# Kernel tuning notes

Measured on AMD Instinct MI355X. Metric: run time of the kernel, lower is better.

## Reference

```python
"""Hybrid diffusion / flow-matching backbone: DEPTH layers of a single trunk in which every
layer splits its mixing width into two parallel head groups that read the same adaLN-modulated
RMSNorm input through ONE combined input projection:
  group A (HY_WIDTH channels): Hyena order-2 gated long convolution with bidirectional implicit
          filters applied by FFT (zero padded to 2L), gates from width-3 centred convolutions;
  group B (ATT_HEADS heads): windowed grouped-query attention (|i-j| <= WINDOW) with learned
          per-head sink logit and 2-D axial rotary over the latent grid, computed in banded blocks.
Group outputs are RMS-normalised per group, concatenated and sent through ONE output projection,
then a gated residual add; a SwiGLU FFN follows. Context tokens form an un-noised prefix that
uses the same weights (modulated by c_ctx) and reads only context tokens; latent attention
queries read their window plus all context keys in one softmax.
Inputs: x (BATCH, SEQ, D_MODEL), c (BATCH, D_MODEL), ctx (BATCH, CTX_LEN, D_MODEL), c_ctx (D_MODEL,),
per-layer weights stacked on a leading DEPTH axis.
Output: latent stream after the final RMSNorm, (BATCH, SEQ, D_MODEL).
"""
import math
import jax, jax.numpy as jnp
from jax import lax

D_MODEL = 2048
BATCH = 2
SEQ = 4096
DEPTH = 4

CTX_LEN = 256
GRID_W = 64
HY_WIDTH = 1024
ATT_HEADS = 8
KV_HEADS = 2
HEAD_DIM = 128
Q_PER_KV = ATT_HEADS // KV_HEADS
ATT_WIDTH = ATT_HEADS * HEAD_DIM
KV_WIDTH = KV_HEADS * HEAD_DIM
MIX_WIDTH = HY_WIDTH + ATT_WIDTH
IN_WIDTH = 3 * HY_WIDTH + ATT_WIDTH + 2 * KV_WIDTH
SPLITS = [3 * HY_WIDTH, 3 * HY_WIDTH + ATT_WIDTH, 3 * HY_WIDTH + ATT_WIDTH + KV_WIDTH]
HY_ORDER = 2
SHORT_CONV = 3
FILT_BANDS = 16
FILT_EMB = 1 + 2 * FILT_BANDS
FILT_HIDDEN = 64
DECAY_TARGET = 1e-2
FAST_DECAY_PCT = 0.3
SLOW_DECAY_PCT = 1.5
DECAY_MIN = math.log(DECAY_TARGET) / SLOW_DECAY_PCT
DECAY_MAX = math.log(DECAY_TARGET) / FAST_DECAY_PCT
WINDOW = 128
BLOCK = 128
ROPE_BASE = 10000.0
ROPE_PAIRS = HEAD_DIM // 4
SCALE = HEAD_DIM ** -0.5
NEG = -1e30
D_FF = -(-8 * D_MODEL // (3 * 256)) * 256
EPS = 1e-6


def rmsnorm(x, g):
    xf = x.astype(jnp.float32)
    y = xf * lax.rsqrt(jnp.mean(xf * xf, axis=-1, keepdims=True) + EPS)
    return y.astype(x.dtype) * g


def adaln(x, g, shift, scale):
    return rmsnorm(x, g) * (1.0 + scale) + shift


def short_conv(u, w, b):
    L = u.shape[1]
    pad = SHORT_CONV // 2
    up = jnp.pad(u, ((0, 0), (pad, pad), (0, 0)))
    return sum(up[:, j:j + L] * w[j] for j in range(SHORT_CONV)) + b


def hyena_filters(L, w1, b1, w2, b2, w3, freq):
    t = jnp.linspace(0.0, 1.0, L, dtype=jnp.float32)[:, None]
    w = (2.0 * math.pi / L) * jnp.arange(L, dtype=jnp.float32)[:, None]
    bands = jnp.linspace(1e-4, FILT_BANDS - 1, FILT_BANDS, dtype=jnp.float32)[None, :]
    emb = jnp.concatenate([t, jnp.cos(bands * w), -jnp.sin(bands * w)], axis=-1)
    hid = jnp.sin(freq * (emb @ w1 + b1))
    hid = jnp.sin(freq * (hid @ w2 + b2))
    h = (hid @ w3).reshape(L, HY_ORDER, 2, HY_WIDTH)
    deltas = jnp.abs(jnp.linspace(DECAY_MIN, DECAY_MAX, HY_WIDTH, dtype=jnp.float32))
    window = jnp.exp(-t * deltas)
    return h * window[:, None, None, :].astype(h.dtype)


def bidir_long_conv(z, h_fwd, h_bwd, bias):
    L = z.shape[1]
    taps = jnp.concatenate([h_fwd, jnp.zeros_like(h_fwd[:1]), h_bwd[:0:-1]], axis=0).astype(jnp.float32)
    tf = jnp.fft.rfft(taps, n=2 * L, axis=0)
    zf = jnp.fft.rfft(z.astype(jnp.float32), n=2 * L, axis=1)
    y = jnp.fft.irfft(zf * tf[None], n=2 * L, axis=1)[:, :L]
    return y.astype(z.dtype) + z * bias


def hyena_mixer(u, conv_w, conv_b, filt, filt_bias):
    u = short_conv(u, conv_w, conv_b)
    x1, x2, z = jnp.split(u, 3, axis=-1)
    for o, gate in enumerate((x1, x2)):
        z = gate * bidir_long_conv(z, filt[:, o, 0], filt[:, o, 1], filt_bias[o])
    return z


def rope_2d(x):
    L = x.shape[1]
    rows = L // GRID_W
    row = jnp.repeat(jnp.arange(rows, dtype=jnp.float32), GRID_W)
    col = jnp.tile(jnp.arange(GRID_W, dtype=jnp.float32), rows)
    inv = ROPE_BASE ** (-jnp.arange(ROPE_PAIRS, dtype=jnp.float32) / ROPE_PAIRS)

    def rot(xa, pos):
        ang = pos[:, None] * inv[None, :]
        cos = jnp.cos(ang)[None, :, None, :].astype(xa.dtype)
        sin = jnp.sin(ang)[None, :, None, :].astype(xa.dtype)
        a, b = jnp.split(xa, 2, axis=-1)
        return jnp.concatenate([a * cos - b * sin, a * sin + b * cos], axis=-1)

    half = HEAD_DIM // 2
    return jnp.concatenate([rot(x[..., :half], row), rot(x[..., half:], col)], axis=-1)


def window_attention(q, k, v, kc, vc, sink):
    B, L = q.shape[:2]
    C = kc.shape[1]
    nb = L // BLOCK
    nw = 3 * BLOCK
    qb = q.reshape(B, nb, BLOCK, KV_HEADS, Q_PER_KV, HEAD_DIM)

    def band(t):
        tp = jnp.pad(t, ((0, 0), (BLOCK, BLOCK), (0, 0), (0, 0))).reshape(B, nb + 2, BLOCK, KV_HEADS, HEAD_DIM)
        return jnp.concatenate([tp[:, :-2], tp[:, 1:-1], tp[:, 2:]], axis=2)

    kw, vw = band(k), band(v)
    s_win = jnp.einsum('bnqkgd,bnskd->bnkgqs', qb, kw).astype(jnp.float32) * SCALE
    qpos = jnp.arange(nb)[:, None, None] * BLOCK + jnp.arange(BLOCK)[None, :, None]
    kpos = jnp.arange(nb)[:, None, None] * BLOCK + jnp.arange(nw)[None, None, :] - BLOCK
    valid = (jnp.abs(kpos - qpos) <= WINDOW) & (kpos >= 0) & (kpos < L)
    s_win = jnp.where(valid[None, :, None, None], s_win, NEG)
    s_ctx = jnp.einsum('bnqkgd,bckd->bnkgqc', qb, kc).astype(jnp.float32) * SCALE
    s_sink = jnp.broadcast_to(sink.astype(jnp.float32).reshape(1, 1, KV_HEADS, Q_PER_KV, 1, 1),
                              s_win.shape[:-1] + (1,))
    p = jax.nn.softmax(jnp.concatenate([s_win, s_ctx, s_sink], axis=-1), axis=-1).astype(v.dtype)
    o = (jnp.einsum('bnkgqs,bnskd->bnqkgd', p[..., :nw], vw)
         + jnp.einsum('bnkgqc,bckd->bnqkgd', p[..., nw:nw + C], vc))
    return o.reshape(B, L, ATT_WIDTH)


def context_attention(qc, kc, vc, sink):
    B, C = qc.shape[:2]
    qg = qc.reshape(B, C, KV_HEADS, Q_PER_KV, HEAD_DIM)
    s = jnp.einsum('bqkgd,bckd->bkgqc', qg, kc).astype(jnp.float32) * SCALE
    s_sink = jnp.broadcast_to(sink.astype(jnp.float32).reshape(1, KV_HEADS, Q_PER_KV, 1, 1), s.shape[:-1] + (1,))
    p = jax.nn.softmax(jnp.concatenate([s, s_sink], axis=-1), axis=-1).astype(vc.dtype)
    o = jnp.einsum('bkgqc,bckd->bqkgd', p[..., :C], vc)
    return o.reshape(B, C, ATT_WIDTH)


def merge_groups(y_hy, y_at, g_hy, g_at, w_out):
    return jnp.concatenate([rmsnorm(y_hy, g_hy), rmsnorm(y_at, g_at)], axis=-1) @ w_out


def swiglu(h, w_gate, w_up, w_down):
    return (jax.nn.silu(h @ w_gate) * (h @ w_up)) @ w_down


def setup_inputs(seed: int = 0) -> dict:
    key = jax.random.key(seed)
    ks = jax.random.split(key, 32)

    def nrm(k, shape, s):
        return jax.random.normal(k, shape, jnp.float32) * s

    return {
        'x': nrm(ks[0], (BATCH, SEQ, D_MODEL), 1.0),
        'c': nrm(ks[1], (BATCH, D_MODEL), 1.0),
        'ctx': nrm(ks[2], (BATCH, CTX_LEN, D_MODEL), 1.0),
        'c_ctx': nrm(ks[3], (D_MODEL,), 1.0),
        'norm_mix_g': 1.0 + nrm(ks[4], (DEPTH, D_MODEL), 0.02),
        'norm_ffn_g': 1.0 + nrm(ks[5], (DEPTH, D_MODEL), 0.02),
        'w_mod': nrm(ks[6], (DEPTH, D_MODEL, 6 * D_MODEL), D_MODEL ** -0.5),
        'b_mod': nrm(ks[7], (DEPTH, 6 * D_MODEL), 0.02),
        'w_in': nrm(ks[8], (DEPTH, D_MODEL, IN_WIDTH), D_MODEL ** -0.5),
        'conv_w': nrm(ks[9], (DEPTH, SHORT_CONV, 3 * HY_WIDTH), SHORT_CONV ** -0.5),
        'conv_b': nrm(ks[10], (DEPTH, 3 * HY_WIDTH), 0.02),
        'filt_w1': nrm(ks[11], (DEPTH, FILT_EMB, FILT_HIDDEN), FILT_EMB ** -0.5),
        'filt_b1': nrm(ks[12], (DEPTH, FILT_HIDDEN), 0.1),
        'filt_w2': nrm(ks[13], (DEPTH, FILT_HIDDEN, FILT_HIDDEN), FILT_HIDDEN ** -0.5),
        'filt_b2': nrm(ks[14], (DEPTH, FILT_HIDDEN), 0.1),
        'filt_w3': nrm(ks[15], (DEPTH, FILT_HIDDEN, HY_ORDER * 2 * HY_WIDTH), 0.02),
        'filt_freq': 1.0 + nrm(ks[16], (DEPTH, FILT_HIDDEN), 0.02),
        'filt_bias': nrm(ks[17], (DEPTH, HY_ORDER, HY_WIDTH), 1.0),
        'attn_sink': nrm(ks[18], (DEPTH, ATT_HEADS), 0.5),
        'out_norm_hy': 1.0 + nrm(ks[19], (DEPTH, HY_WIDTH), 0.02),
        'out_norm_att': 1.0 + nrm(ks[20], (DEPTH, ATT_WIDTH), 0.02),
        'w_out': nrm(ks[21], (DEPTH, MIX_WIDTH, D_MODEL), MIX_WIDTH ** -0.5),
        'w_gate': nrm(ks[22], (DEPTH, D_MODEL, D_FF), D_MODEL ** -0.5),
        'w_up': nrm(ks[23], (DEPTH, D_MODEL, D_FF), D_MODEL ** -0.5),
        'w_down': nrm(ks[24], (DEPTH, D_FF, D_MODEL), D_FF ** -0.5),
        'final_g': 1.0 + nrm(ks[25], (D_MODEL,), 0.02),
    }


def reference(x, c, ctx, c_ctx, norm_mix_g, norm_ffn_g, w_mod, b_mod, w_in, conv_w, conv_b,
              filt_w1, filt_b1, filt_w2, filt_b2, filt_w3, filt_freq, filt_bias, attn_sink,
              out_norm_hy, out_norm_att, w_out, w_gate, w_up, w_down, final_g):
    B, L, _ = x.shape
    C = ctx.shape[1]
    silu_c = jax.nn.silu(c)
    silu_cc = jax.nn.silu(c_ctx)
    xc = ctx
    for i in range(DEPTH):
        last = i == DEPTH - 1
        mod = (silu_c @ w_mod[i] + b_mod[i]).reshape(B, 6, 1, D_MODEL)
        modc = (silu_cc @ w_mod[i] + b_mod[i]).reshape(6, D_MODEL)
        filt_args = (filt_w1[i], filt_b1[i], filt_w2[i], filt_b2[i], filt_w3[i], filt_freq[i])

        h = adaln(x, norm_mix_g[i], mod[:, 0], mod[:, 1])
        p_hy, q, k, v = jnp.split(h @ w_in[i], SPLITS, axis=-1)
        hc = adaln(xc, norm_mix_g[i], modc[0], modc[1])
        if last:
            kc, vc = jnp.split(hc @ w_in[i][:, SPLITS[1]:], 2, axis=-1)
        else:
            pc_hy, qc, kc, vc = jnp.split(hc @ w_in[i], SPLITS, axis=-1)
        kc = kc.reshape(B, C, KV_HEADS, HEAD_DIM)
        vc = vc.reshape(B, C, KV_HEADS, HEAD_DIM)

        q = rope_2d(q.reshape(B, L, ATT_HEADS, HEAD_DIM))
        k = rope_2d(k.reshape(B, L, KV_HEADS, HEAD_DIM))
        v = v.reshape(B, L, KV_HEADS, HEAD_DIM)
        y_at = window_attention(q, k, v, kc, vc, attn_sink[i])
        filt = hyena_filters(L, *filt_args)
        y_hy = hyena_mixer(p_hy, conv_w[i], conv_b[i], filt, filt_bias[i])
        x = x + mod[:, 2] * merge_groups(y_hy, y_at, out_norm_hy[i], out_norm_att[i], w_out[i])

        x = x + mod[:, 5] * swiglu(adaln(x, norm_ffn_g[i], mod[:, 3], mod[:, 4]), w_gate[i], w_up[i], w_down[i])

        if not last:
            filt_c = hyena_filters(C, *filt_args)
            yc_hy = hyena_mixer(pc_hy, conv_w[i], conv_b[i], filt_c, filt_bias[i])
            yc_at = context_attention(qc.reshape(B, C, ATT_HEADS, HEAD_DIM), kc, vc, attn_sink[i])
            xc = xc + modc[2] * merge_groups(yc_hy, yc_at, out_norm_hy[i], out_norm_att[i], w_out[i])
            xc = xc + modc[5] * swiglu(adaln(xc, norm_ffn_g[i], modc[3], modc[4]), w_gate[i], w_up[i], w_down[i])
    return rmsnorm(x, final_g)
```

## Files before the change

### kernel.hip

```cpp
#include <hip/hip_runtime.h>
#include <cstdint>
#include <cstdio>
#define LAS __attribute__((address_space(3)))
#define GAS __attribute__((address_space(1)))
#define MK_LANE_ASM(l) asm volatile("v_mbcnt_lo_u32_b32 %0, -1, 0\n\tv_mbcnt_hi_u32_b32 %0, -1, %0" : "=v"(l))
namespace pg8 {
#define PG8_LAS __attribute__((address_space(3)))
typedef unsigned short bf16_t;
typedef short bf16x8 __attribute__((ext_vector_type(8)));
typedef float f32x4 __attribute__((ext_vector_type(4)));
typedef unsigned u32x4 __attribute__((ext_vector_type(4)));
constexpr int BM = 256, BK = 64, HALF = 128, HTB = HALF * BK * 2  , STAGE_BYTES = 8 * HTB, NXCD = 8, WGM = 8;

__host__ __device__ __forceinline__ int lds_byte(int r, int c) { const int st = (r >> 4) * 2 + (c >> 5), rr = r & 15, cc = c & 31, ob = rr * 64 + cc * 2; return st * 1024 + (ob ^ (((ob >> 9) & 1) << 5)); }
__host__ __device__ __forceinline__ void stage_rc(int b, int& R, int& C) { const int st = b / 1024, sb = b % 1024, swz = sb ^ (((sb >> 9) & 1) << 5); R = (st >> 1) * 16 + swz / 64; C = (st & 1) * 32 + (swz % 64) / 2; }
__host__ __device__ __forceinline__ int perm32(int rho) { const int n = rho >> 4, i = rho & 15; return 8 * (i >> 2) + 4 * n + (i & 3); }

struct Unit { int pm, pn; };
struct Gemm { const bf16_t* A; const bf16_t* Bt; int M, N, K, lda, ldb; };

struct StaticOrder {
    int nM, nN, nwg, G, c;
    __host__ __device__ void init(int M, int N, int G_, int c_) { nM = M / BM; nN = N / BM; nwg = nM * nN; G = G_; c = c_; }
    __host__ __device__ bool next(int i, Unit& u) const {
        const long L = (long)i * G + c; if (L >= nwg) return false;
        int wgid = (int)L; { const int q = nwg / NXCD, r = nwg % NXCD, xcd = wgid % NXCD, off = wgid / NXCD; wgid = (xcd < r ? xcd * (q + 1) : r * (q + 1) + (xcd - r) * q) + off; }
        const int nig = WGM * nN, gid = wgid / nig, fm = gid * WGM, gsz = (nM - fm) < WGM ? (nM - fm) : WGM;
        u.pm = fm + ((wgid % nig) % gsz); u.pn = (wgid % nig) / gsz; return true;
    }
    __device__ __forceinline__ void a_ready(const Unit&) const {}
    __device__ __forceinline__ void done(const Unit&) const {}
};

template <class Epi, class Sched, bool ALIGN_EPI = false, bool SP2 = false>
__device__ __forceinline__ void gemm_phase(PG8_LAS unsigned char* lds, const Gemm g, const Sched& S, const Epi& E, const int wave_s) {
    int lane_; MK_LANE_ASM(lane_); int wv_ = wave_s; asm volatile("" : "+s"(wv_)); const int wid = wv_, lane = lane_, tid = wid * 64 + lane, wr = wid >> 2, wc = wid & 3, fr = lane & 15, fq = lane >> 4;
    const int K = g.K, nt = K / BK;
    unsigned voffA[2], voffB[2];
#pragma unroll
    for (int i = 0; i < 2; ++i) { int R, C; stage_rc(tid * 16 + i * 8192, R, C); const int Rb = Epi::PERM ? ((R & ~31) + perm32(R & 31)) : R;
        voffA[i] = (unsigned)(R * g.lda + C) * 2u; voffB[i] = (unsigned)(Rb * g.ldb + C) * 2u; }
    const size_t kstep = (size_t)(BK * 2);
    const size_t hstepA = (size_t)HALF * g.lda * 2, hstepB = (size_t)HALF * g.ldb * 2;
    const size_t tstepA = 2 * hstepA, tstepB = 2 * hstepB;
    const unsigned ldsw = (unsigned)wid * 1024u;
    const int aoff = lds_byte(wr * 64 + fr, fq * 8), boff = lds_byte(wc * 32 + fr, fq * 8);
#define PG8_SA(b, h) (((b) * 2 + (h)) * HTB)
#define PG8_SB(b, h) ((4 + (b) * 2 + (h)) * HTB)
#define PG8_STAGE(bufoff, gbase, voff) do { _Pragma("unroll") for (int _i = 0; _i < 2; ++_i) \
        __builtin_amdgcn_global_load_lds((const unsigned*)((const char*)(gbase) + (voff)[_i]), (PG8_LAS unsigned*)(lds + (bufoff) + ldsw + _i * 8192), 16, 0, 0); } while (0)
#define PG8_LDA(dst, b, h) do { _Pragma("unroll") for (int m = 0; m < 4; ++m) _Pragma("unroll") for (int k = 0; k < 2; ++k) dst[m][k] = *(const PG8_LAS bf16x8*)(lds + PG8_SA(b, h) + aoff + m * 2048 + k * 1024); } while (0)
#define PG8_LDB(dst, b, h) do { _Pragma("unroll") for (int n = 0; n < 2; ++n) _Pragma("unroll") for (int k = 0; k < 2; ++k) dst[n][k] = *(const PG8_LAS bf16x8*)(lds + PG8_SB(b, h) + boff + n * 2048 + k * 1024); } while (0)
#define PG8_MMA(ai, bj, At, Bt) do { __builtin_amdgcn_s_setprio(1); _Pragma("unroll") for (int m = 0; m < 4; ++m) _Pragma("unroll") for (int n = 0; n < 2; ++n) _Pragma("unroll") for (int k = 0; k < 2; ++k) \
        acc[ai][bj][m][n] = __builtin_amdgcn_mfma_f32_16x16x32_bf16(Bt[n][k], At[m][k], acc[ai][bj][m][n], 0, 0, 0); __builtin_amdgcn_s_setprio(0); } while (0)
#define PG8_WAIT_V(n) asm volatile("s_waitcnt vmcnt(" #n ")" ::: "memory")
#define PG8_WAIT_L(n) asm volatile("s_waitcnt lgkmcnt(" #n ")" ::: "memory")
#define PG8_BAR __builtin_amdgcn_s_barrier()
#define PG8_SCHED __builtin_amdgcn_sched_barrier(0)
    Unit cur, nxt; int ui = 0;
    (void)S.next(0, cur);
    f32x4 acc[2][2][4][2];
#pragma unroll
    for (int a = 0; a < 2; ++a)
#pragma unroll
        for (int b = 0; b < 2; ++b)
#pragma unroll
            for (int m = 0; m < 4; ++m)
#pragma unroll
                for (int n = 0; n < 2; ++n) acc[a][b][m][n] = (f32x4){0.f, 0.f, 0.f, 0.f};
    bf16x8 At[4][2], B0[2][2], B1[2][2];
    const char* cA = (const char*)g.A + (size_t)cur.pm * tstepA; const char* cB = (const char*)g.Bt + (size_t)cur.pn * tstepB;
    S.a_ready(cur);
    if constexpr (SP2) {
        PG8_STAGE(PG8_SB(0, 0), cB, voffB); PG8_STAGE(PG8_SB(0, 1), cB + hstepB, voffB); PG8_STAGE(PG8_SA(0, 0), cA, voffA); PG8_STAGE(PG8_SA(0, 1), cA + hstepA, voffA);
        if (wr == 1) PG8_BAR;
        PG8_WAIT_V(2); PG8_BAR;
        PG8_STAGE(PG8_SB(1, 0), cB + kstep, voffB); PG8_STAGE(PG8_SA(1, 0), cA + kstep, voffA); PG8_STAGE(PG8_SB(1, 1), cB + hstepB + kstep, voffB);
        PG8_WAIT_V(6); PG8_BAR;
    } else {
        PG8_STAGE(PG8_SB(0, 0), cB, voffB); PG8_STAGE(PG8_SA(0, 0), cA, voffA); PG8_STAGE(PG8_SB(0, 1), cB + hstepB, voffB); PG8_STAGE(PG8_SA(0, 1), cA + hstepA, voffA);
        if (wr == 1) PG8_BAR;
        PG8_WAIT_V(4); PG8_BAR;
        PG8_STAGE(PG8_SB(1, 0), cB + kstep, voffB); PG8_STAGE(PG8_SA(1, 0), cA + kstep, voffA); PG8_STAGE(PG8_SB(1, 1), cB + hstepB + kstep, voffB);
        PG8_WAIT_V(6); PG8_BAR;
    }
    for (;;) {
        const bool has_next = S.next(ui + 1, nxt);
        const char* nA = has_next ? (const char*)g.A + (size_t)nxt.pm * tstepA : cA; const char* nB = has_next ? (const char*)g.Bt + (size_t)nxt.pn * tstepB : cB;
        for (int t = 0; t < nt; t += 2) {
            const bool last = (t == nt - 2);
            const char* a1 = cA + (size_t)(t + 1) * kstep;
            const char* a2 = last ? nA : cA + (size_t)(t + 2) * kstep; const char* b2 = last ? nB : cB + (size_t)(t + 2) * kstep;
            const char* a3 = a2 + kstep; const char* b3 = b2 + kstep;
            if (last && has_next) S.a_ready(nxt);
            if constexpr (SP2) {
            PG8_LDB(B0, 0, 0); PG8_LDB(B1, 0, 1); PG8_SCHED; PG8_LDA(At, 0, 0); PG8_STAGE(PG8_SA(1, 1), a1 + hstepA, voffA);
            PG8_WAIT_V(8); PG8_WAIT_L(0); PG8_BAR; PG8_MMA(0, 0, At, B0); PG8_MMA(0, 1, At, B1); PG8_BAR; PG8_SCHED;
            PG8_LDA(At, 0, 1); PG8_STAGE(PG8_SB(0, 0), b2, voffB); PG8_STAGE(PG8_SB(0, 1), b2 + hstepB, voffB); PG8_STAGE(PG8_SA(0, 0), a2, voffA);
            PG8_WAIT_V(8); PG8_WAIT_L(0); PG8_BAR; PG8_MMA(1, 0, At, B0); PG8_MMA(1, 1, At, B1); PG8_BAR; PG8_SCHED;
            PG8_LDB(B0, 1, 0); PG8_LDB(B1, 1, 1); PG8_SCHED; PG8_LDA(At, 1, 0); PG8_STAGE(PG8_SA(0, 1), a2 + hstepA, voffA);
            PG8_WAIT_V(8); PG8_WAIT_L(0); PG8_BAR; PG8_MMA(0, 0, At, B0); PG8_MMA(0, 1, At, B1); PG8_BAR; PG8_SCHED;
            PG8_LDA(At, 1, 1); PG8_STAGE(PG8_SB(1, 0), b3, voffB); PG8_STAGE(PG8_SB(1, 1), b3 + hstepB, voffB); PG8_STAGE(PG8_SA(1, 0), a3, voffA);
            PG8_WAIT_V(8); PG8_WAIT_L(0); PG8_BAR; PG8_MMA(1, 0, At, B0); PG8_MMA(1, 1, At, B1); PG8_BAR; PG8_SCHED;
            } else {
            PG8_LDB(B0, 0, 0); PG8_SCHED; PG8_LDA(At, 0, 0); PG8_STAGE(PG8_SA(1, 1), a1 + hstepA, voffA);
            PG8_WAIT_L(8); PG8_BAR; PG8_WAIT_L(0); PG8_MMA(0, 0, At, B0); PG8_BAR; PG8_SCHED;
            PG8_LDB(B1, 0, 1); PG8_STAGE(PG8_SB(0, 0), b2, voffB);
            PG8_BAR; PG8_WAIT_L(0); PG8_MMA(0, 1, At, B1); PG8_BAR;
            PG8_LDA(At, 0, 1); PG8_STAGE(PG8_SA(0, 0), a2, voffA);
            PG8_BAR; PG8_WAIT_L(0); PG8_MMA(1, 0, At, B0); PG8_BAR; PG8_SCHED;
            PG8_STAGE(PG8_SB(0, 1), b2 + hstepB, voffB);
            PG8_WAIT_V(6); PG8_BAR; PG8_MMA(1, 1, At, B1); PG8_BAR;
            PG8_LDB(B0, 1, 0); PG8_SCHED; PG8_LDA(At, 1, 0); PG8_STAGE(PG8_SA(0, 1), a2 + hstepA, voffA);
            PG8_WAIT_L(8); PG8_BAR; PG8_WAIT_L(0); PG8_MMA(0, 0, At, B0); PG8_BAR; PG8_SCHED;
            PG8_LDB(B1, 1, 1); PG8_STAGE(PG8_SB(1, 0), b3, voffB);
            PG8_BAR; PG8_WAIT_L(0); PG8_MMA(0, 1, At, B1); PG8_BAR;
            PG8_LDA(At, 1, 1); PG8_STAGE(PG8_SA(1, 0), a3, voffA);
            PG8_BAR; PG8_WAIT_L(0); PG8_MMA(1, 0, At, B0); PG8_BAR; PG8_SCHED;
            PG8_STAGE(PG8_SB(1, 1), b3 + hstepB, voffB);
            PG8_WAIT_V(6); PG8_BAR; PG8_MMA(1, 1, At, B1); PG8_BAR;
            }
        }
        if constexpr (ALIGN_EPI) { if (wr == 0) PG8_BAR; }
        if constexpr (!Epi::AFTER_DRAIN) { E(acc, cur, wr, wc, fr, fq); S.done(cur); }
        if (!has_next) break;
#pragma unroll
        for (int a = 0; a < 2; ++a)
#pragma unroll
            for (int b = 0; b < 2; ++b)
#pragma unroll
                for (int m = 0; m < 4; ++m)
#pragma unroll
                    for (int n = 0; n < 2; ++n) acc[a][b][m][n] = (f32x4){0.f, 0.f, 0.f, 0.f};
        cur = nxt; cA = nA; cB = nB; ++ui;
        if constexpr (ALIGN_EPI) { if (wr == 1) PG8_BAR; }
    }
    PG8_WAIT_V(0);
    if constexpr (!ALIGN_EPI) { if (wr == 0) PG8_BAR; }
    PG8_BAR;
    if constexpr (Epi::AFTER_DRAIN) { E.fused(acc, cur, wr, wc, fr, fq, lds, wid, lane); S.done(cur); }
#undef PG8_SA
#undef PG8_SB
#undef PG8_STAGE
#undef PG8_LDA
#undef PG8_LDB
#undef PG8_MMA
#undef PG8_WAIT_V
#undef PG8_WAIT_L
#undef PG8_BAR
#undef PG8_SCHED
}
}

#define XB_TMO      128
#define XB_XCNT(j)  (256  + 64 * (j))
#define XB_XSUB(j)  (1280 + 64 * (j))
#define XB_XGEN(j)  (2304 + 64 * (j))
#define XB_TOP      3328
#define XB_TOPGEN   3392
#define XCD_BAR_WORDS 3456
#define XB_SPIN_CAP (1u << 18)

__device__ __forceinline__ unsigned xb_ld(unsigned* p)              { return __hip_atomic_load(p, __ATOMIC_RELAXED, __HIP_MEMORY_SCOPE_AGENT); }
__device__ __forceinline__ unsigned xb_add(unsigned* p, unsigned v) { return __hip_atomic_fetch_add(p, v, __ATOMIC_RELAXED, __HIP_MEMORY_SCOPE_AGENT); }
__device__ __forceinline__ unsigned xb_xcc_id() { return (unsigned)__builtin_amdgcn_s_getreg((3 << 11) | 20) & 0xFu; }
#define XB_SPIN(cond, bar) do { unsigned _sp = 0; while (cond) { __builtin_amdgcn_s_sleep(1); \
    if ((++_sp & 255u) == 0u) { if (xb_ld(&(bar)[XB_TMO])) break; if (_sp > XB_SPIN_CAP) { atomicAdd(&(bar)[XB_TMO], 1u); break; } } } } while (0)

struct XcdBarrier {
    unsigned* bar; unsigned x;
    volatile LAS unsigned* st;
};

__device__ __forceinline__ XcdBarrier xcd_barrier_post(unsigned* bar, volatile LAS unsigned* st) {
    XcdBarrier b; b.bar = bar; b.x = xb_xcc_id(); b.st = st;
    if (threadIdx.x == 0) (void)xb_add(&bar[XB_XCNT(b.x)], 1u);
    return b;
}
__device__ __forceinline__ void xcd_barrier_complete(unsigned* bar, unsigned x, unsigned& nloc, unsigned& nx) {
    const unsigned G = gridDim.x * gridDim.y * gridDim.z;
    unsigned sum, cnt, mine, sp = 0u;
    for (;;) {
        sum = 0u; cnt = 0u; mine = 0u;
#pragma unroll
        for (unsigned j = 0; j < 16; ++j) { const unsigned c = xb_ld(&bar[XB_XCNT(j)]); sum += c; cnt += (c > 0u) ? 1u : 0u; mine = (j == x) ? c : mine; }
        if (sum == G) break;
        __builtin_amdgcn_s_sleep(1);
        if ((++sp & 255u) == 0u) { if (xb_ld(&bar[XB_TMO])) break; if (sp > XB_SPIN_CAP) { atomicAdd(&bar[XB_TMO], 1u); break; } }
    }
    nloc = mine > 0u ? mine : 1u; nx = cnt > 0u ? cnt : 1u;
}

__device__ __forceinline__ void xcd_barrier(const XcdBarrier& b, const int wave_s) {
    int xb_lane_; MK_LANE_ASM(xb_lane_); const bool xb_t0 = (wave_s == 0) && (xb_lane_ == 0);
    asm volatile("s_waitcnt vmcnt(0)" ::: "memory");
    __syncthreads();
    if (xb_t0) {
        unsigned* bar = b.bar;
        __builtin_amdgcn_s_waitcnt(0);
        unsigned nloc = b.st[0], nx = b.st[1];
        if (nloc == 0u) { xcd_barrier_complete(bar, b.x, nloc, nx); b.st[0] = nloc; b.st[1] = nx; }
        const unsigned old = xb_add(&bar[XB_XSUB(b.x)], 1u);
        const unsigned gen = old / nloc;
        if (old + 1u == (gen + 1u) * nloc) {
            __builtin_amdgcn_fence(__ATOMIC_RELEASE, "agent");
            asm volatile("s_waitcnt vmcnt(0)" ::: "memory");
            const unsigned og = xb_add(&bar[XB_TOP], 1u);
            const unsigned tg = og / nx;
            if (og + 1u == (tg + 1u) * nx) xb_add(&bar[XB_TOPGEN], 1u);
            else XB_SPIN(xb_ld(&bar[XB_TOPGEN]) == tg, bar);
            __builtin_amdgcn_fence(__ATOMIC_ACQUIRE, "agent");
            xb_add(&bar[XB_XGEN(b.x)], 1u);
            asm volatile("s_waitcnt vmcnt(0)" ::: "memory");
        } else {
            XB_SPIN(xb_ld(&bar[XB_XGEN(b.x)]) == gen, bar);
            __builtin_amdgcn_fence(__ATOMIC_ACQUIRE, "agent");
            asm volatile("s_waitcnt vmcnt(0)" ::: "memory");
        }
    }
    __syncthreads();
}


namespace mk {
using pg8::bf16_t; using pg8::f32x4; using pg8::Unit; using pg8::BM; using pg8::HALF;
typedef unsigned u32x4 __attribute__((ext_vector_type(4)));
typedef unsigned u32x2 __attribute__((ext_vector_type(2)));
typedef float f32x2 __attribute__((ext_vector_type(2)));

constexpr int D = 2048, BATCH = 2, SEQ = 4096, DEPTH = 4, CTX = 256;
constexpr int HY = 1024, NH = 8, NKV = 2, HD = 128, ATTW = 1024, KVW = 256;
constexpr int INW = 4608, FF = 5632, GU = 2 * FF, FH = 64, FE = 33;
constexpr int ML = BATCH * SEQ, MC = BATCH * CTX, MT = ML + MC;
constexpr float EPS = 1e-6f;
constexpr float LOG2E = 1.4426950408889634f;
constexpr float QSCALE = 0.08838834764831845f * LOG2E;
constexpr int WINDOW = 128;
constexpr int NWAVES = 8, NTHR = 512;
constexpr int MOD_KC = 8;

constexpr size_t al(size_t x) { return (x + 255) & ~(size_t)255; }
constexpr size_t WS_CTL = 0, CTL_BYTES = 1u << 20;
constexpr size_t WS_X = CTL_BYTES;
constexpr size_t WS_AN = WS_X + al((size_t)MT * D * 4);
constexpr size_t WS_SSQ = WS_AN + al((size_t)MT * D * 2);
constexpr size_t WS_PHY = WS_SSQ + al((size_t)MT * 32 * 4);
constexpr size_t WS_Q = WS_PHY + al((size_t)3 * HY * MT * 2);
constexpr size_t WS_K = WS_Q + al((size_t)MT * ATTW * 2);
constexpr size_t WS_V = WS_K + al((size_t)MT * KVW * 2);
constexpr size_t WS_YM = WS_V + al((size_t)MT * KVW * 2);
constexpr size_t WS_SSHY = WS_YM + al((size_t)MT * D * 2);
constexpr size_t WS_HB = WS_SSHY + al((size_t)HY * MT * 4);
constexpr size_t WS_MODP = WS_HB + al((size_t)MT * FF * 2);
constexpr size_t WS_MOD = WS_MODP + al((size_t)MOD_KC * DEPTH * 3 * 6 * D * 4);
constexpr size_t WS_GMV = WS_MOD + al((size_t)DEPTH * 3 * 6 * D * 4);
constexpr size_t WS_SHWIN = WS_GMV + al((size_t)DEPTH * 2 * 3 * D * 4);
constexpr size_t WS_SHWGU = WS_SHWIN + al((size_t)DEPTH * 3 * INW * 4);
constexpr size_t WS_HIDL = WS_SHWGU + al((size_t)DEPTH * 3 * GU * 4);
constexpr size_t WS_HIDC = WS_HIDL + al((size_t)DEPTH * SEQ * FH * 4);
constexpr size_t WS_ROPE = WS_HIDC + al((size_t)DEPTH * CTX * FH * 4);
constexpr size_t WS_FLT = WS_ROPE + al((size_t)64 * 32 * 2 * 4);
constexpr size_t WS_FLTC = WS_FLT + al((size_t)DEPTH * 4 * HY * SEQ * 4);
constexpr size_t WS_WIN = WS_FLTC + al((size_t)DEPTH * 4 * HY * CTX * 4);
constexpr size_t WS_WOUT = WS_WIN + al((size_t)DEPTH * INW * D * 2);
constexpr size_t WS_WGU = WS_WOUT + al((size_t)DEPTH * D * D * 2);
constexpr size_t WS_WD = WS_WGU + al((size_t)DEPTH * GU * D * 2);
constexpr size_t WS_END = WS_WD + al((size_t)DEPTH * D * FF * 2);
constexpr int CW_BAR = 4096;

constexpr int RING_BYTES = 135168  , MISC_OFF = RING_BYTES + 320, LDS_BYTES = RING_BYTES + 4096;

__device__ __forceinline__ unsigned f2bf(float f) { unsigned u = __builtin_bit_cast(unsigned, f); return (u + 0x7fffu + ((u >> 16) & 1u)) >> 16; }
__device__ __forceinline__ unsigned pk2(float lo, float hi) { return f2bf(lo) | (f2bf(hi) << 16); }
__device__ __forceinline__ float bf_lo(unsigned w) { return __builtin_bit_cast(float, w << 16); }
__device__ __forceinline__ float bf_hi(unsigned w) { return __builtin_bit_cast(float, w & 0xffff0000u); }
__device__ __forceinline__ float bf1(bf16_t b) { return __builtin_bit_cast(float, (unsigned)b << 16); }
__device__ __forceinline__ float wave_sum(float v) {
#pragma unroll
    for (int o = 1; o < 64; o <<= 1) v += __shfl_xor(v, o);
    return v;
}
__device__ __forceinline__ float wave_max(float v) {
#pragma unroll
    for (int o = 1; o < 64; o <<= 1) v = fmaxf(v, __shfl_xor(v, o));
    return v;
}
__device__ __forceinline__ int vec_of_panel(int pm) { return pm < 16 ? 0 : (pm < 32 ? 1 : 2); }
__device__ __forceinline__ int vec_of_row(int row) { return row < SEQ ? 0 : (row < ML ? 1 : 2); }
__host__ __device__ __forceinline__ int qk_dim(int j) { const int wc = j >> 5, fq = (j >> 3) & 3, n = (j >> 2) & 1, e = j & 3, idx = wc * 16 + fq * 4 + e; return (idx < 32 ? idx : idx + 32) + 32 * n; }

#define FRESH_IDS int lane_; MK_LANE_ASM(lane_); int wv_ = wave_s; asm volatile("" : "+s"(wv_)); const int lane = lane_, wave = wv_, tid = wv_ * 64 + lane_; (void)lane; (void)wave; (void)tid
struct Params {
    const float* in[26];
    float* out;
    unsigned char* ws;
    int ph_lo, ph_hi;
};
typedef __attribute__((address_space(4))) const Params* KP;
#define FRESH_KP KP Pp; { unsigned long long ki_ = (unsigned long long)__builtin_amdgcn_kernarg_segment_ptr(); asm volatile("" : "+s"(ki_)); Pp = (KP)ki_; }

__device__ __forceinline__ void load_rstd8(const float* ssq, int row0, int fq, float (&rs)[2][4]) {
#pragma unroll
    for (int ai = 0; ai < 2; ++ai)
#pragma unroll
        for (int m = 0; m < 4; ++m) {
            const int row = row0 + ai * HALF + m * 16;
            const f32x4 a = *(const f32x4*)(ssq + ((size_t)(2 * fq) * MT + row) * 4), b = *(const f32x4*)(ssq + ((size_t)(2 * fq + 1) * MT + row) * 4);
            float s = ((a[0] + a[1]) + (a[2] + a[3])) + ((b[0] + b[1]) + (b[2] + b[3]));
            s += __shfl_xor(s, 16); s += __shfl_xor(s, 32);
            rs[ai][m] = 1.0f / sqrtf(s * (1.0f / D) + EPS);
        }
}

struct EpiIn {
    static constexpr bool PERM = true, AFTER_DRAIN = false;
    const float* ssq; const float* shw;
    bf16_t* PHY; bf16_t* Q; bf16_t* Kb; bf16_t* Vb; const float* rope;
    __device__ __forceinline__ void operator()(const f32x4 (&acc)[2][2][4][2], const Unit& u, int wr, int wc, int fr_, int fq_) const {
        int fr = fr_, fq = fq_; asm volatile("" : "+v"(fr), "+v"(fq));
        const int row0 = u.pm * BM + wr * 64 + fr, v = vec_of_panel(u.pm);
        float rs[2][4]; load_rstd8(ssq, row0, fq, rs);
        const int cpos = wc * 32 + 8 * fq;
        const int colb = u.pn * BM + cpos;
        f32x4 sh[2][2];
#pragma unroll
        for (int bj = 0; bj < 2; ++bj)
#pragma unroll
            for (int n = 0; n < 2; ++n) sh[bj][n] = *(const f32x4*)(shw + (size_t)v * INW + colb + bj * HALF + 4 * n);
        if (u.pn < 12) {
#pragma unroll
            for (int ai = 0; ai < 2; ++ai)
#pragma unroll
                for (int m = 0; m < 4; ++m) { const int row = row0 + ai * HALF + m * 16; const float r = rs[ai][m];
#pragma unroll
                    for (int bj = 0; bj < 2; ++bj)
#pragma unroll
                        for (int n = 0; n < 2; ++n) { const f32x4 x = acc[ai][bj][m][n] * r + sh[bj][n];
                            u32x2 w; w.x = pk2(x[0], x[1]); w.y = pk2(x[2], x[3]);
                            const int cg = (colb + bj * HALF) / 4 + n;
                            *(u32x2*)(PHY + ((size_t)cg * MT + row) * 4) = w; } }
        } else if (u.pn < 17) {
            const bool isq = u.pn < 16, latent = u.pm < 32;
            const int axis = wc >> 1, p0 = (wc * 16 + fq * 4) & 31;
            const float qs = isq ? QSCALE : 1.0f;
#pragma unroll
            for (int ai = 0; ai < 2; ++ai)
#pragma unroll
                for (int m = 0; m < 4; ++m) { const int row = row0 + ai * HALF + m * 16; const float r = rs[ai][m];
                    const int l = row & (SEQ - 1), pos = axis ? (l & 63) : (l >> 6);
                    f32x4 t0 = (f32x4){1.f, 0.f, 1.f, 0.f}, t1 = t0;
                    if (latent) { const f32x4* tp = (const f32x4*)(rope + ((size_t)pos * 32 + p0) * 2); t0 = tp[0]; t1 = tp[1]; }
                    const float cs[4] = {t0[0], t0[2], t1[0], t1[2]}, sn[4] = {t0[1], t0[3], t1[1], t1[3]};
#pragma unroll
                    for (int bj = 0; bj < 2; ++bj) { const f32x4 a = acc[ai][bj][m][0] * r + sh[bj][0], b = acc[ai][bj][m][1] * r + sh[bj][1];
                        float ra[4], rb[4];
#pragma unroll
                        for (int e = 0; e < 4; ++e) { ra[e] = (a[e] * cs[e] - b[e] * sn[e]) * qs; rb[e] = (a[e] * sn[e] + b[e] * cs[e]) * qs; }
                        u32x4 w; w.x = pk2(ra[0], ra[1]); w.y = pk2(ra[2], ra[3]); w.z = pk2(rb[0], rb[1]); w.w = pk2(rb[2], rb[3]);
                        bf16_t* dst = isq ? Q + (size_t)row * ATTW + (u.pn - 12) * BM + bj * HALF + cpos : Kb + (size_t)row * KVW + bj * HALF + cpos;
                        *(u32x4*)dst = w; } }
        } else {
#pragma unroll
            for (int ai = 0; ai < 2; ++ai)
#pragma unroll
                for (int m = 0; m < 4; ++m) { const int row = row0 + ai * HALF + m * 16; const float r = rs[ai][m];
#pragma unroll
                    for (int bj = 0; bj < 2; ++bj) { const f32x4 a = acc[ai][bj][m][0] * r + sh[bj][0], b = acc[ai][bj][m][1] * r + sh[bj][1];
                        u32x4 w; w.x = pk2(a[0], a[1]); w.y = pk2(a[2], a[3]); w.z = pk2(b[0], b[1]); w.w = pk2(b[2], b[3]);
                        *(u32x4*)(Vb + (size_t)row * KVW + bj * HALF + cpos) = w; } }
        }
    }
};

struct EpiOutA {
    static constexpr bool PERM = true, AFTER_DRAIN = false;
    float* X; const float* gate;
    const float* sshy;
    __device__ __forceinline__ void operator()(const f32x4 (&acc)[2][2][4][2], const Unit& u, int wr, int wc, int fr_, int fq_) const {
        int fr = fr_, fq = fq_; asm volatile("" : "+v"(fr), "+v"(fq));
        const int row0 = u.pm * BM + wr * 64 + fr, v = vec_of_panel(u.pm);
        const int colb = u.pn * BM + wc * 32 + 8 * fq;
        f32x4 gt[2][2];
#pragma unroll
        for (int bj = 0; bj < 2; ++bj)
#pragma unroll
            for (int n = 0; n < 2; ++n) gt[bj][n] = *(const f32x4*)(gate + (size_t)v * 6 * D + colb + bj * HALF + 4 * n);
#pragma unroll
        for (int ai = 0; ai < 2; ++ai)
#pragma unroll
            for (int m = 0; m < 4; ++m) { const int row = row0 + ai * HALF + m * 16;
                const float r = 1.0f / sqrtf(sshy[row] * (1.0f / HY) + EPS);
                float* xr = X + (size_t)row * D + colb;
#pragma unroll
                for (int bj = 0; bj < 2; ++bj)
#pragma unroll
                    for (int n = 0; n < 2; ++n) { f32x4* px = (f32x4*)(xr + bj * HALF + 4 * n); *px = *px + gt[bj][n] * (acc[ai][bj][m][n] * r); } }
    }
};

struct EpiResid {
    static constexpr bool PERM = true, AFTER_DRAIN = false;
    float* X; const float* gate; const float* gnext  ; bf16_t* AN; float* ssq;
    __device__ __forceinline__ void operator()(const f32x4 (&acc)[2][2][4][2], const Unit& u, int wr, int wc, int fr_, int fq_) const {
        int fr = fr_, fq = fq_; asm volatile("" : "+v"(fr), "+v"(fq));
        const int row0 = u.pm * BM + wr * 64 + fr, v = vec_of_panel(u.pm);
        const int colb = u.pn * BM + wc * 32 + 8 * fq;
        f32x4 gt[2][2], gn[2][2];
#pragma unroll
        for (int bj = 0; bj < 2; ++bj)
#pragma unroll
            for (int n = 0; n < 2; ++n) { gt[bj][n] = *(const f32x4*)(gate + (size_t)v * 6 * D + colb + bj * HALF + 4 * n);
                gn[bj][n] = gnext ? *(const f32x4*)(gnext + (size_t)v * D + colb + bj * HALF + 4 * n) : (f32x4){0.f, 0.f, 0.f, 0.f}; }
#pragma unroll
        for (int ai = 0; ai < 2; ++ai)
#pragma unroll
            for (int m = 0; m < 4; ++m) { const int row = row0 + ai * HALF + m * 16;
                float* xr = X + (size_t)row * D + colb; float s = 0.f;
#pragma unroll
                for (int bj = 0; bj < 2; ++bj) { f32x4 x[2];
#pragma unroll
                    for (int n = 0; n < 2; ++n) { f32x4* px = (f32x4*)(xr + bj * HALF + 4 * n); x[n] = *px + gt[bj][n] * acc[ai][bj][m][n]; *px = x[n];
                        s += (x[n][0] * x[n][0] + x[n][1] * x[n][1]) + (x[n][2] * x[n][2] + x[n][3] * x[n][3]); }
                    if (gnext) { const f32x4 a = x[0] * gn[bj][0], b = x[1] * gn[bj][1];
                        u32x4 w; w.x = pk2(a[0], a[1]); w.y = pk2(a[2], a[3]); w.z = pk2(b[0], b[1]); w.w = pk2(b[2], b[3]);
                        *(u32x4*)(AN + (size_t)row * D + colb + bj * HALF) = w; } }
                s += __shfl_xor(s, 16); s += __shfl_xor(s, 32);
                if (fq == 0) ssq[((size_t)u.pn * MT + row) * 4 + wc] = s; }
    }
};

struct EpiGU {
    static constexpr bool PERM = true, AFTER_DRAIN = false;
    const float* ssq; const float* shw;
    bf16_t* HB;
    __device__ __forceinline__ void operator()(const f32x4 (&acc)[2][2][4][2], const Unit& u, int wr, int wc, int fr_, int fq_) const {
        int fr = fr_, fq = fq_; asm volatile("" : "+v"(fr), "+v"(fq));
        const int row0 = u.pm * BM + wr * 64 + fr, v = vec_of_panel(u.pm);
        float rs[2][4]; load_rstd8(ssq, row0, fq, rs);
        const int colb = u.pn * BM + wc * 32 + 8 * fq;
        f32x4 sh[2][2];
#pragma unroll
        for (int bj = 0; bj < 2; ++bj)
#pragma unroll
            for (int n = 0; n < 2; ++n) sh[bj][n] = *(const f32x4*)(shw + (size_t)v * GU + colb + bj * HALF + 4 * n);
#pragma unroll
        for (int ai = 0; ai < 2; ++ai)
#pragma unroll
            for (int m = 0; m < 4; ++m) { const int row = row0 + ai * HALF + m * 16; const float r = rs[ai][m];
#pragma unroll
                for (int bj = 0; bj < 2; ++bj) { const f32x4 g = acc[ai][bj][m][0] * r + sh[bj][0], up = acc[ai][bj][m][1] * r + sh[bj][1];
                    float h[4];
#pragma unroll
                    for (int e = 0; e < 4; ++e) h[e] = g[e] * __builtin_amdgcn_rcpf(1.0f + __builtin_amdgcn_exp2f(-g[e] * LOG2E)) * up[e];
                    u32x2 w; w.x = pk2(h[0], h[1]); w.y = pk2(h[2], h[3]);
                    const int ff = (colb + bj * HALF) >> 1;
                    *(u32x2*)(HB + (size_t)row * FF + ff) = w; } }
    }
};

template <class RowMap>
__device__ __forceinline__ void transpose_item(const float* W, int K, int N, bf16_t* WT, LAS float* scr, int item, int lane, const RowMap& rm) {
    const int nblk = N / 32, kb = item / nblk, nb = item % nblk, k0 = 64 * kb, n0 = 32 * nb;
#pragma unroll 8
    for (int i = 0; i < 32; ++i) { const int kk = 2 * i + (lane >> 5); scr[kk * 33 + (lane & 31)] = W[(size_t)(k0 + kk) * N + n0 + (lane & 31)]; }
    asm volatile("s_waitcnt lgkmcnt(0)" ::: "memory");
    const int c = lane & 7;
#pragma unroll
    for (int j = 0; j < 4; ++j) { const int n = (lane >> 3) + 8 * j; const LAS float* s = scr + (8 * c) * 33 + n;
        u32x4 o; o.x = pk2(s[0 * 33], s[1 * 33]); o.y = pk2(s[2 * 33], s[3 * 33]); o.z = pk2(s[4 * 33], s[5 * 33]); o.w = pk2(s[6 * 33], s[7 * 33]);
        *(u32x4*)(WT + (size_t)rm(n0 + n) * K + k0 + 8 * c) = o; }
    asm volatile("s_waitcnt lgkmcnt(0)" ::: "memory");
}
struct MapId { __device__ __forceinline__ int operator()(int n) const { return n; } };
struct MapIn { __device__ __forceinline__ int operator()(int n) const {
    if (n < 3 * HY || n >= 3 * HY + ATTW + KVW) return n;
    const int h0 = (n - 3 * HY) & ~127, d = (n - 3 * HY) & 127;
    const int nn = (d >> 5) & 1, base = d - 32 * nn, idx = base < 32 ? base : base - 32, wc = idx >> 4, fq = (idx >> 2) & 3, e = idx & 3;
    return 3 * HY + h0 + 32 * wc + 8 * fq + 4 * nn + e; } };
struct MapGU { int up; __device__ __forceinline__ int operator()(int n) const { return (n >> 2) * 8 + up * 4 + (n & 3); } };

__device__ __forceinline__ float silu_acc(float v) { return v / (1.f + expf(-v)); }

__device__ __forceinline__ void p0a(LAS unsigned char* lds, int G, const int wave_s) {
    FRESH_IDS; FRESH_KP;
    unsigned char* ws = Pp->ws;
    const int gw = blockIdx.x * NWAVES + wave, NGW = G * NWAVES;
    const int gt = blockIdx.x * NTHR + tid, NGT = G * NTHR;
    { const f32x4* xs = (const f32x4*)Pp->in[0]; const f32x4* cs = (const f32x4*)Pp->in[2]; f32x4* X = (f32x4*)(ws + WS_X);
      const int nl = ML * D / 4, nt = MT * D / 4;
      for (int i = gt; i < nt; i += NGT) X[i] = i < nl ? xs[i] : cs[i - nl]; }
    { float* rope = (float*)(ws + WS_ROPE);
      for (int i = gt; i < 64 * 32; i += NGT) { const int pos = i >> 5, p = i & 31; const float inv = powf(10000.f, -(float)p / 32.f); const float ang = (float)pos * inv; rope[2 * i] = cosf(ang); rope[2 * i + 1] = sinf(ang); }
    }
    LAS float* SV = (LAS float*)(lds + 98304);
    for (int i = tid; i < 3 * D; i += NTHR) SV[i] = silu_acc(i < 2 * D ? Pp->in[1][i] : Pp->in[3][i - 2 * D]);
    __syncthreads();
    { float* MODP = (float*)(ws + WS_MODP);
      constexpr int KCH = D / MOD_KC, NCH = 6 * D / 256, NIT = DEPTH * NCH * MOD_KC;
      for (int it = gw; it < NIT; it += NGW) {
          const int kc = it % MOD_KC, nc = (it / MOD_KC) % NCH, layer = it / (MOD_KC * NCH);
          const float* W = Pp->in[6] + (size_t)layer * D * 6 * D + (size_t)(kc * KCH) * 6 * D + nc * 256 + lane * 4;
          f32x4 a0 = {0.f, 0.f, 0.f, 0.f}, a1 = a0, a2 = a0;
#pragma unroll 8
          for (int k = 0; k < KCH; ++k) { const f32x4 w = *(const f32x4*)(W + (size_t)k * 6 * D); const int kk = kc * KCH + k;
              a0 += w * SV[kk]; a1 += w * SV[D + kk]; a2 += w * SV[2 * D + kk]; }
          float* o = MODP + ((size_t)(kc * DEPTH + layer) * 3) * 6 * D + nc * 256 + lane * 4;
          *(f32x4*)o = a0; *(f32x4*)(o + 6 * D) = a1; *(f32x4*)(o + 12 * D) = a2; } }
    { for (int it = gw; it < DEPTH * (SEQ + CTX); it += NGW) {
          const int layer = it / (SEQ + CTX), r = it % (SEQ + CTX); const bool isc = r >= SEQ; const int l = isc ? r - SEQ : r, L = isc ? CTX : SEQ;
          const float* w1 = Pp->in[11] + (size_t)layer * FE * FH; const float* b1 = Pp->in[12] + layer * FH; const float* w2 = Pp->in[13] + (size_t)layer * FH * FH; const float* b2 = Pp->in[14] + layer * FH; const float* fr = Pp->in[16] + layer * FH;
          float emb = 0.f;
          if (lane < FE) { const float t = (float)l / (float)(L - 1); const float w = (2.0f * 3.14159265358979323846f / (float)L) * (float)l;
              if (lane == 0) emb = t; else { const int bi = (lane - 1) & 15; const float band = 1e-4f + (float)bi * ((15.0f - 1e-4f) / 15.0f); emb = lane <= 16 ? cosf(band * w) : -sinf(band * w); } }
          float a = b1[lane];
          for (int j = 0; j < FE; ++j) a += __shfl(emb, j) * w1[j * FH + lane];
          const float h1 = sinf(fr[lane] * a);
          float c = b2[lane];
          for (int j = 0; j < FH; ++j) c += __shfl(h1, j) * w2[j * FH + lane];
          float* dst = isc ? (float*)(ws + WS_HIDC) + ((size_t)layer * CTX + l) * FH : (float*)(ws + WS_HIDL) + ((size_t)layer * SEQ + l) * FH;
          dst[lane] = sinf(fr[lane] * c); } }
    { LAS float* scr = (LAS float*)(lds + wave * 8704);
      constexpr int I_IN = (D / 64) * (INW / 32), I_OUT = (D / 64) * (D / 32), I_G = (D / 64) * (FF / 32), I_D = (FF / 64) * (D / 32);
      constexpr int PER = I_IN + I_OUT + 2 * I_G + I_D;
      for (int it = gw; it < DEPTH * PER; it += NGW) {
          const int layer = it / PER; int r = it % PER;
          if (r < I_IN) { transpose_item(Pp->in[8] + (size_t)layer * D * INW, D, INW, (bf16_t*)(ws + WS_WIN) + (size_t)layer * INW * D, scr, r, lane, MapIn{}); continue; } r -= I_IN;
          if (r < I_OUT) { transpose_item(Pp->in[21] + (size_t)layer * D * D, D, D, (bf16_t*)(ws + WS_WOUT) + (size_t)layer * D * D, scr, r, lane, MapId{}); continue; } r -= I_OUT;
          if (r < I_G) { transpose_item(Pp->in[22] + (size_t)layer * D * FF, D, FF, (bf16_t*)(ws + WS_WGU) + (size_t)layer * GU * D, scr, r, lane, MapGU{0}); continue; } r -= I_G;
          if (r < I_G) { transpose_item(Pp->in[23] + (size_t)layer * D * FF, D, FF, (bf16_t*)(ws + WS_WGU) + (size_t)layer * GU * D, scr, r, lane, MapGU{1}); continue; } r -= I_G;
          transpose_item(Pp->in[24] + (size_t)layer * FF * D, FF, D, (bf16_t*)(ws + WS_WD) + (size_t)layer * D * FF, scr, r, lane, MapId{}); } }
}

__device__ __forceinline__ void p0b(int G, const int wave_s) {
    FRESH_IDS; FRESH_KP;
    unsigned char* ws = Pp->ws; const int gt = blockIdx.x * NTHR + tid, NGT = G * NTHR;
    const float* MODP = (const float*)(ws + WS_MODP); float* MOD = (float*)(ws + WS_MOD);
    constexpr int NTOT = DEPTH * 3 * 6 * D;
    for (int i = gt; i < NTOT; i += NGT) { const int layer = i / (3 * 6 * D), n = i % (6 * D); float s = Pp->in[7][(size_t)layer * 6 * D + n];
#pragma unroll
        for (int kc = 0; kc < MOD_KC; ++kc) { const int rest = i % (3 * 6 * D); s += MODP[((size_t)(kc * DEPTH + layer) * 3) * 6 * D + rest]; }
        MOD[i] = s; }
}

__device__ __forceinline__ void p0c(LAS unsigned char* lds, int G, const int wave_s) {
    FRESH_IDS; FRESH_KP;
    unsigned char* ws = Pp->ws;
    const int gw = blockIdx.x * NWAVES + wave, NGW = G * NWAVES;
    const int gt = blockIdx.x * NTHR + tid, NGT = G * NTHR;
    const float* MOD = (const float*)(ws + WS_MOD);
    { float* GMV = (float*)(ws + WS_GMV);
      for (int i = gt; i < DEPTH * 2 * 3 * D; i += NGT) { const int c = i % D, v = (i / D) % 3, which = (i / (3 * D)) % 2, layer = i / (6 * D);
          const float g = which ? Pp->in[5][layer * D + c] : Pp->in[4][layer * D + c];
          GMV[i] = g * (1.0f + MOD[((size_t)layer * 3 + v) * 6 * D + (which ? 4 : 1) * D + c]); } }
    { constexpr int PER = (INW + GU) / 32;
      for (int it = gw; it < DEPTH * PER; it += NGW) { const int layer = it / PER, r0 = (it % PER) * 32; const bool isin = r0 < INW;
          const bf16_t* wbase = isin ? (const bf16_t*)(ws + WS_WIN) + ((size_t)layer * INW + r0) * D : (const bf16_t*)(ws + WS_WGU) + ((size_t)layer * GU + (r0 - INW)) * D;
          const float* sh = MOD + (size_t)layer * 3 * 6 * D + (isin ? 0 : 3) * D;
          float k0 = 0.f, k1 = 0.f, k2 = 0.f;
#pragma nounroll
          for (int rr = 0; rr < 32; ++rr) { const bf16_t* wrow = wbase + (size_t)rr * D;
              float a0 = 0.f, a1 = 0.f, a2 = 0.f;
#pragma unroll
              for (int j = 0; j < 4; ++j) { const int k = lane * 8 + 512 * j; const u32x4 w = *(const u32x4*)(wrow + k);
                  const float wf[8] = {bf_lo(w.x), bf_hi(w.x), bf_lo(w.y), bf_hi(w.y), bf_lo(w.z), bf_hi(w.z), bf_lo(w.w), bf_hi(w.w)};
#pragma unroll
                  for (int e = 0; e < 8; ++e) { a0 += wf[e] * sh[k + e]; a1 += wf[e] * sh[6 * D + k + e]; a2 += wf[e] * sh[12 * D + k + e]; } }
              a0 = wave_sum(a0); a1 = wave_sum(a1); a2 = wave_sum(a2);
              if (lane == rr) { k0 = a0; k1 = a1; k2 = a2; } }
          if (lane < 32) { float* o = isin ? (float*)(ws + WS_SHWIN) + (size_t)layer * 3 * INW + r0 + lane : (float*)(ws + WS_SHWGU) + (size_t)layer * 3 * GU + (r0 - INW) + lane;
              const int st = isin ? INW : GU; o[0] = k0; o[st] = k1; o[2 * st] = k2; } } }
    { const float* X = (const float*)(ws + WS_X); bf16_t* AN = (bf16_t*)(ws + WS_AN); float* SSQ = (float*)(ws + WS_SSQ);
      for (int row = gw; row < MT; row += NGW) { const int v = vec_of_row(row); const float* xr = X + (size_t)row * D; float s = 0.f;
#pragma unroll
          for (int j = 0; j < 4; ++j) { const int c = lane * 8 + 512 * j; const f32x4 a = *(const f32x4*)(xr + c), b = *(const f32x4*)(xr + c + 4);
              s += (a[0] * a[0] + a[1] * a[1]) + (a[2] * a[2] + a[3] * a[3]) + (b[0] * b[0] + b[1] * b[1]) + (b[2] * b[2] + b[3] * b[3]);
              float gm[8];
#pragma unroll
              for (int e = 0; e < 8; ++e) gm[e] = Pp->in[4][c + e] * (1.0f + MOD[(size_t)v * 6 * D + 1 * D + c + e]);
              u32x4 w; w.x = pk2(a[0] * gm[0], a[1] * gm[1]); w.y = pk2(a[2] * gm[2], a[3] * gm[3]); w.z = pk2(b[0] * gm[4], b[1] * gm[5]); w.w = pk2(b[2] * gm[6], b[3] * gm[7]);
              *(u32x4*)(AN + (size_t)row * D + c) = w; }
          s = wave_sum(s);
          if (lane < 32) SSQ[((size_t)(lane >> 2) * MT + row) * 4 + (lane & 3)] = lane == 0 ? s : 0.f; } }
    { constexpr int CB = HY / 8, IT_L = (SEQ / 512) * CB, IT_C = CB, PER = IT_L + IT_C;
      for (int it = blockIdx.x; it < DEPTH * PER; it += G) {
          const int layer = it / PER; int r = it % PER; const bool isc = r >= IT_L; if (isc) r -= IT_L;
          const int cb = r % CB, lb = r / CB, c0 = cb * 8, L = isc ? CTX : SEQ, l = lb * 512 + tid;
          const float* w3 = Pp->in[15] + (size_t)layer * FH * 4096 + c0;
          if (l < L) {
              const float* hp = (isc ? (const float*)(ws + WS_HIDC) + ((size_t)layer * CTX + l) * FH : (const float*)(ws + WS_HIDL) + ((size_t)layer * SEQ + l) * FH);
              float acc[4][8];
#pragma unroll
              for (int od = 0; od < 4; ++od)
#pragma unroll
                  for (int e = 0; e < 8; ++e) acc[od][e] = 0.f;
#pragma nounroll
              for (int k4 = 0; k4 < 16; ++k4) { const f32x4 h4 = *(const f32x4*)(hp + 4 * k4);
#pragma unroll
                  for (int kk = 0; kk < 4; ++kk) { const float* wk = w3 + (size_t)(4 * k4 + kk) * 4096;
#pragma unroll
                      for (int od = 0; od < 4; ++od)
#pragma unroll
                          for (int e = 0; e < 8; ++e) acc[od][e] += h4[kk] * wk[od * 1024 + e]; } }
              const float t = (float)l / (float)(L - 1);
              f32x2* tf = isc ? (f32x2*)(ws + WS_FLTC) + (size_t)layer * HY * CTX : (f32x2*)(ws + WS_FLT) + (size_t)layer * HY * SEQ;
              f32x2* tb = isc ? (f32x2*)(ws + WS_FLTC) + (size_t)(DEPTH + layer) * HY * CTX : (f32x2*)(ws + WS_FLT) + (size_t)(DEPTH + layer) * HY * SEQ;
#pragma unroll
              for (int e = 0; e < 8; ++e) { const int c = c0 + e;
                  const float dmin = -3.0701134573253945f, dmax = -15.350567286626973f;
                  const float delta = fabsf(dmin + (float)c * ((dmax - dmin) / 1023.f));
                  const float wdw = expf(-t * delta);
                  tf[(size_t)c * L + l] = (f32x2){acc[0][e] * wdw, acc[2][e] * wdw};
                  tb[(size_t)c * L + l] = l == 0 ? (f32x2){0.f, 0.f} : (f32x2){acc[1][e] * wdw, acc[3][e] * wdw}; }
          } } }
}

__device__ __forceinline__ void attn_simple(LAS unsigned char* lds, int layer, int G, int nrows, const int wave_s) {
    FRESH_IDS; FRESH_KP;
    unsigned char* ws = Pp->ws;
    const bf16_t* Q = (const bf16_t*)(ws + WS_Q); const bf16_t* Kb = (const bf16_t*)(ws + WS_K); const bf16_t* Vb = (const bf16_t*)(ws + WS_V);
    bf16_t* YM = (bf16_t*)(ws + WS_YM);
    LAS float* qs = (LAS float*)lds + wave * HD;
    LAS float* ps = (LAS float*)(lds + 4096) + wave * 640;
    LAS float* red = (LAS float*)(lds + 4096 + 8 * 640 * 4);
    const int h = wave, kv = h >> 2;
    const float sk = Pp->in[18][layer * NH + h] * LOG2E;
    const float* gat = Pp->in[20] + layer * ATTW; const float* ghy = Pp->in[19] + layer * HY; const float* ZT = (const float*)(ws + WS_SSHY);
    for (int row = blockIdx.x; row < nrows; row += G) {
        { const unsigned w = *(const unsigned*)(Q + (size_t)row * ATTW + h * HD + 2 * lane); qs[2 * lane] = bf_lo(w); qs[2 * lane + 1] = bf_hi(w); }
        int b, j0 = 0, nwin = 0;
        if (row < ML) { b = row / SEQ; const int l = row % SEQ; j0 = l - WINDOW < 0 ? 0 : l - WINDOW; const int j1 = l + WINDOW > SEQ - 1 ? SEQ - 1 : l + WINDOW; nwin = j1 - j0 + 1; }
        else b = (row - ML) / CTX;
        const int nk = nwin + CTX;
        float mx = -3.0e38f;
        for (int j = lane; j < nk; j += 64) {
            const int krow = j < nwin ? b * SEQ + j0 + j : ML + b * CTX + (j - nwin);
            const bf16_t* kr = Kb + (size_t)krow * KVW + kv * HD;
            float s = 0.f;
#pragma unroll
            for (int d = 0; d < HD; d += 8) { const u32x4 w = *(const u32x4*)(kr + d);
                s += qs[d] * bf_lo(w.x) + qs[d + 1] * bf_hi(w.x) + qs[d + 2] * bf_lo(w.y) + qs[d + 3] * bf_hi(w.y) + qs[d + 4] * bf_lo(w.z) + qs[d + 5] * bf_hi(w.z) + qs[d + 6] * bf_lo(w.w) + qs[d + 7] * bf_hi(w.w); }
            ps[j] = s; mx = fmaxf(mx, s);
        }
        mx = fmaxf(wave_max(mx), sk);
        float sum = 0.f;
        for (int j = lane; j < nk; j += 64) { const float e = __builtin_amdgcn_exp2f(ps[j] - mx); ps[j] = e; sum += e; }
        sum = wave_sum(sum) + __builtin_amdgcn_exp2f(sk - mx);
        float o0 = 0.f, o1 = 0.f;
        for (int j = 0; j < nk; ++j) {
            const int krow = j < nwin ? b * SEQ + j0 + j : ML + b * CTX + (j - nwin);
            const unsigned w = *(const unsigned*)(Vb + (size_t)krow * KVW + kv * HD + 2 * lane);
            const float pj = ps[j]; o0 += pj * bf_lo(w); o1 += pj * bf_hi(w);
        }
        const float inv = 1.f / sum; o0 *= inv; o1 *= inv;
        const float part = wave_sum(o0 * o0 + o1 * o1);
        const float z0 = ZT[(size_t)(2 * tid) * MT + row], z1 = ZT[(size_t)(2 * tid + 1) * MT + row];
        const float parth = wave_sum(z0 * z0 + z1 * z1);
        __syncthreads();
        if (lane == 0) { red[wave] = part; red[8 + wave] = parth; }
        __syncthreads();
        float tot = 0.f, toth = 0.f;
#pragma unroll
        for (int i = 0; i < 8; ++i) { tot += red[i]; toth += red[8 + i]; }
        const float r = 1.0f / sqrtf(tot * (1.0f / ATTW) + EPS), rh = 1.0f / sqrtf(toth * (1.0f / HY) + EPS);
        const int c = h * HD + 2 * lane;
        *(unsigned*)(YM + (size_t)row * D + HY + c) = pk2(o0 * r * gat[c], o1 * r * gat[c + 1]);
        *(unsigned*)(YM + (size_t)row * D + 2 * tid) = pk2(z0 * rh * ghy[2 * tid], z1 * rh * ghy[2 * tid + 1]);
    }
    __syncthreads();
}

__device__ __forceinline__ float phy_at(const bf16_t* PHY, int row, int ch) { return bf1(PHY[((size_t)(ch >> 2) * MT + row) * 4 + (ch & 3)]); }
__device__ __forceinline__ float sconv(const bf16_t* PHY, const float* cw, const float* cb, int row, int ch, int l, int L) {
    float a = cb[ch] + cw[3 * HY + ch] * phy_at(PHY, row, ch);
    if (l > 0) a += cw[ch] * phy_at(PHY, row - 1, ch);
    if (l < L - 1) a += cw[2 * 3 * HY + ch] * phy_at(PHY, row + 1, ch);
    return a;
}
template <int L>
__device__ __forceinline__ void hyena_direct(LAS unsigned char* lds, int layer, int G, int row_base, const int wave_s) {
    FRESH_IDS; FRESH_KP;
    unsigned char* ws = Pp->ws;
    constexpr int TPB = L < NTHR ? L : NTHR, NI = L / TPB;
    const bf16_t* PHY = (const bf16_t*)(ws + WS_PHY); float* ZT = (float*)(ws + WS_SSHY);
    const f32x2* TF = L == SEQ ? (const f32x2*)(ws + WS_FLT) + (size_t)layer * HY * SEQ : (const f32x2*)(ws + WS_FLTC) + (size_t)layer * HY * CTX;
    const f32x2* TB = L == SEQ ? (const f32x2*)(ws + WS_FLT) + (size_t)(DEPTH + layer) * HY * SEQ : (const f32x2*)(ws + WS_FLTC) + (size_t)(DEPTH + layer) * HY * CTX;
    const float* cw = Pp->in[9] + (size_t)layer * 3 * 3 * HY; const float* cb = Pp->in[10] + (size_t)layer * 3 * HY;
    const float* fbias = Pp->in[17] + (size_t)layer * 2 * HY;
    LAS float* G0 = (LAS float*)lds; LAS float* G1 = G0 + 2 * L; LAS float* z = G1 + 2 * L;
    for (int it = blockIdx.x; it < HY * BATCH; it += G) {
        const int c = it % HY, seq = it / HY, row0 = row_base + seq * L;
        __syncthreads();
#pragma nounroll
        for (int d = tid; d < L; d += NTHR) {
            { const f32x2 f = TF[(size_t)c * L + d]; G0[L - 1 + d] = f.x; G1[L - 1 + d] = f.y; }
            if (d > 0) { const f32x2 bk = TB[(size_t)c * L + d]; G0[L - 1 - d] = bk.x; G1[L - 1 - d] = bk.y; }
            z[d] = sconv(PHY, cw, cb, row0 + d, 2 * HY + c, d, L);
        }
        __syncthreads();
#pragma unroll
        for (int o = 0; o < 2; ++o) {
            LAS float* Gg = o ? G1 : G0;
            float acc[NI], zn[NI];
#pragma unroll
            for (int i = 0; i < NI; ++i) acc[i] = 0.f;
            if (tid < TPB) {
                for (int s = 0; s < L; ++s) { const float zs = z[s];
#pragma unroll
                    for (int i = 0; i < NI; ++i) acc[i] += zs * Gg[tid + TPB * i - s + L - 1]; }
                const float fb = fbias[o * HY + c];
#pragma nounroll
                for (int i = 0; i < NI; ++i) { const int t = tid + TPB * i; zn[i] = sconv(PHY, cw, cb, row0 + t, o * HY + c, t, L) * (acc[i] + fb * z[t]); }
            }
            __syncthreads();
            if (tid < TPB) {
#pragma unroll
                for (int i = 0; i < NI; ++i) z[tid + TPB * i] = zn[i];
            }
            __syncthreads();
        }
        if (tid < TPB) {
#pragma unroll
            for (int i = 0; i < NI; ++i) { const int t = tid + TPB * i; ZT[(size_t)c * MT + row0 + t] = z[t]; } }
    }
    __syncthreads();
}

constexpr int FN = 8192, FPAD = FN + FN / 32;
__device__ __forceinline__ int fpad(int p) { return p + (p >> 5); }
__device__ __forceinline__ f32x2 cmul(f32x2 a, f32x2 b) { return (f32x2){a.x * b.x - a.y * b.y, a.x * b.y + a.y * b.x}; }
__device__ __forceinline__ f32x2 cmulc(f32x2 a, f32x2 b) { return (f32x2){a.x * b.x + a.y * b.y, a.y * b.x - a.x * b.y}; }
template <bool INV> __device__ __forceinline__ f32x2 cmul_tw(f32x2 a, f32x2 w) { return INV ? cmulc(a, w) : cmul(a, w); }
template <bool INV> __device__ __forceinline__ void dft4(f32x2& x0, f32x2& x1, f32x2& x2, f32x2& x3) {
    const f32x2 t0 = x0 + x2, t1 = x0 - x2, t2 = x1 + x3, t3 = x1 - x3;
    const f32x2 jt3 = INV ? (f32x2){-t3.y, t3.x} : (f32x2){t3.y, -t3.x};
    x0 = t0 + t2; x2 = t0 - t2; x1 = t1 + jt3; x3 = t1 - jt3;
}
template <bool INV> __device__ __forceinline__ void dft16(f32x2 (&x)[16]) {
    constexpr float C1 = 0.92387953251128674f, S1 = 0.38268343236508977f, C2 = 0.70710678118654752f;
#pragma unroll
    for (int b = 0; b < 4; ++b) dft4<INV>(x[b], x[4 + b], x[8 + b], x[12 + b]);
    const f32x2 w1 = {C1, -S1}, w2 = {C2, -C2}, w3 = {S1, -C1}, w4 = {0.f, -1.f}, w6 = {-C2, -C2}, w9 = {-C1, S1};
    x[4 * 1 + 1] = cmul_tw<INV>(x[5], w1); x[4 * 1 + 2] = cmul_tw<INV>(x[6], w2); x[4 * 1 + 3] = cmul_tw<INV>(x[7], w3);
    x[4 * 2 + 1] = cmul_tw<INV>(x[9], w2); x[4 * 2 + 2] = cmul_tw<INV>(x[10], w4); x[4 * 2 + 3] = cmul_tw<INV>(x[11], w6);
    x[4 * 3 + 1] = cmul_tw<INV>(x[13], w3); x[4 * 3 + 2] = cmul_tw<INV>(x[14], w6); x[4 * 3 + 3] = cmul_tw<INV>(x[15], w9);
#pragma unroll
    for (int c = 0; c < 4; ++c) dft4<INV>(x[4 * c], x[4 * c + 1], x[4 * c + 2], x[4 * c + 3]);
    f32x2 y[16];
#pragma unroll
    for (int k = 0; k < 16; ++k) y[k] = x[4 * (k & 3) + (k >> 2)];
#pragma unroll
    for (int k = 0; k < 16; ++k) x[k] = y[k];
}
template <bool INV> __device__ __forceinline__ void dft32(f32x2 (&x)[32]) {
    constexpr float CS[16] = {1.f, 0.98078528040323043f, 0.92387953251128674f, 0.83146961230254524f, 0.70710678118654752f, 0.55557023301960218f, 0.38268343236508977f, 0.19509032201612825f,
                              0.f, -0.19509032201612825f, -0.38268343236508977f, -0.55557023301960218f, -0.70710678118654752f, -0.83146961230254524f, -0.92387953251128674f, -0.98078528040323043f};
    constexpr float SN[16] = {0.f, 0.19509032201612825f, 0.38268343236508977f, 0.55557023301960218f, 0.70710678118654752f, 0.83146961230254524f, 0.92387953251128674f, 0.98078528040323043f,
                              1.f, 0.98078528040323043f, 0.92387953251128674f, 0.83146961230254524f, 0.70710678118654752f, 0.55557023301960218f, 0.38268343236508977f, 0.19509032201612825f};
    f32x2 a[16], b[16];
#pragma unroll
    for (int j = 0; j < 16; ++j) { a[j] = x[j] + x[j + 16]; const f32x2 d = x[j] - x[j + 16]; b[j] = cmul_tw<INV>(d, (f32x2){CS[j], -SN[j]}); }
    dft16<INV>(a); dft16<INV>(b);
#pragma unroll
    for (int k = 0; k < 16; ++k) { x[2 * k] = a[k]; x[2 * k + 1] = b[k]; }
}
__device__ __forceinline__ void tw_powers(f32x2 w1, f32x2 (&w)[16]) {
    w[1] = w1; w[2] = cmul(w1, w1); w[3] = cmul(w[2], w1); w[4] = cmul(w[2], w[2]); w[5] = cmul(w[4], w1); w[6] = cmul(w[3], w[3]); w[7] = cmul(w[4], w[3]);
    w[8] = cmul(w[4], w[4]); w[9] = cmul(w[8], w1); w[10] = cmul(w[5], w[5]); w[11] = cmul(w[8], w[3]); w[12] = cmul(w[6], w[6]); w[13] = cmul(w[8], w[5]); w[14] = cmul(w[7], w[7]); w[15] = cmul(w[8], w[7]);
}
__device__ __forceinline__ f32x2 tw_base(float turns) { asm volatile("" : "+v"(turns)); return (f32x2){__builtin_amdgcn_cosf(turns), -__builtin_amdgcn_sinf(turns)}; }
__device__ __forceinline__ void fft_fwd1(f32x2 (&x)[16], LAS f32x2* B, int n2) {
    asm volatile("" : "+v"(n2));
    dft16<false>(x); f32x2 w[16]; tw_powers(tw_base((float)n2 * (1.0f / 8192.f)), w);
    B[fpad(n2)] = x[0];
#pragma unroll
    for (int k = 1; k < 16; ++k) B[fpad(512 * k + n2)] = cmul(x[k], w[k]);
}
__device__ __forceinline__ void fft_fwd2(LAS f32x2* B, int tid) {
    asm volatile("" : "+v"(tid));
    const int b = tid >> 5, n2 = tid & 31, base = 512 * b + n2; f32x2 x[16];
#pragma unroll
    for (int r = 0; r < 16; ++r) x[r] = B[fpad(base + 32 * r)];
    dft16<false>(x); f32x2 w[16]; tw_powers(tw_base((float)n2 * (1.0f / 512.f)), w);
    B[fpad(base)] = x[0];
#pragma unroll
    for (int k = 1; k < 16; ++k) B[fpad(base + 32 * k)] = cmul(x[k], w[k]);
}
__device__ __forceinline__ void fft_fwd3(LAS f32x2* B, int tid) {
    asm volatile("" : "+v"(tid));
    if (tid < 256) { f32x2 x[32]; LAS f32x2* p = B + 33 * tid;
#pragma unroll
        for (int j = 0; j < 32; ++j) x[j] = p[j];
        dft32<false>(x);
#pragma unroll
        for (int j = 0; j < 32; ++j) p[j] = x[j]; }
}
template <int ORD> __device__ __forceinline__ void fft_mid(LAS f32x2* B, const LAS f32x2* F, int tid) {
    asm volatile("" : "+v"(tid));
    if (tid < 256) { f32x2 x[32]; LAS f32x2* p = B + 33 * tid;
#pragma unroll
        for (int j = 0; j < 32; ++j) x[j] = p[j];
        __builtin_amdgcn_sched_barrier(0); dft32<false>(x); __builtin_amdgcn_sched_barrier(0);
        const int k1 = tid >> 4, k2 = tid & 15, kb1 = (16 - k1) & 15, b1 = k1 != 0 ? 1 : 0, kb2 = (16 - k2 - b1) & 15, b2 = (k2 != 0 || b1) ? 1 : 0;
        const LAS f32x2* fa = F + 33 * tid; const LAS f32x2* fb = F + 33 * (16 * kb1 + kb2); const LAS f32x2* fbq = fb + (1 - b2);
        constexpr float SC = 1.0f / (2.0f * (float)FN);
#pragma unroll
        for (int j = 0; j < 32; ++j) { const f32x2 A = fa[j], Bm = j == 0 ? (b2 ? fb[31] : fa[0]) : fbq[31 - j];
            const f32x2 H = ORD == 0 ? (f32x2){(A.x + Bm.x) * SC, (A.y - Bm.y) * SC} : (f32x2){(A.y + Bm.y) * SC, (Bm.x - A.x) * SC};
            x[j] = cmul(x[j], H); if ((j & 7) == 7) __builtin_amdgcn_sched_barrier(0); }
        dft32<true>(x); __builtin_amdgcn_sched_barrier(0);
#pragma unroll
        for (int j = 0; j < 32; ++j) p[j] = x[j]; }
}
__device__ __forceinline__ void fft_inv2(LAS f32x2* B, int tid) {
    asm volatile("" : "+v"(tid));
    const int b = tid >> 5, n2 = tid & 31, base = 512 * b + n2; f32x2 x[16]; f32x2 w[16]; tw_powers(tw_base((float)n2 * (1.0f / 512.f)), w);
    x[0] = B[fpad(base)];
#pragma unroll
    for (int k = 1; k < 16; ++k) x[k] = cmulc(B[fpad(base + 32 * k)], w[k]);
    dft16<true>(x);
#pragma unroll
    for (int r = 0; r < 16; ++r) B[fpad(base + 32 * r)] = x[r];
}
__device__ __forceinline__ void fft_inv1(f32x2 (&x)[16], const LAS f32x2* B, int n2) {
    asm volatile("" : "+v"(n2));
    f32x2 w[16]; tw_powers(tw_base((float)n2 * (1.0f / 8192.f)), w);
    x[0] = B[fpad(n2)];
#pragma unroll
    for (int k = 1; k < 16; ++k) x[k] = cmulc(B[fpad(512 * k + n2)], w[k]);
    dft16<true>(x);
}
#define WG_SYNC() do { asm volatile("s_waitcnt lgkmcnt(0)" ::: "memory"); __builtin_amdgcn_s_barrier(); asm volatile("" ::: "memory"); } while (0)
__device__ __forceinline__ void hy_stage(LAS float* plane, const bf16_t* PHY, int cg, int jc, int tid) {
    asm volatile("" : "+v"(tid));
    const u32x4* src = (const u32x4*)(PHY + (size_t)cg * MT * 4);
#pragma unroll
    for (int k = 0; k < 8; ++k) { const int i = tid + 512 * k; const u32x4 v = src[i];
        const unsigned w0 = (jc & 2) ? v.y : v.x, w1 = (jc & 2) ? v.w : v.z;
        f32x2 o; o.x = (jc & 1) ? bf_hi(w0) : bf_lo(w0); o.y = (jc & 1) ? bf_hi(w1) : bf_lo(w1);
        *(LAS f32x2*)(plane + 2 * i) = o; }
}
__device__ __forceinline__ void hy_sconv(const LAS float* plane, float w0, float w1, float w2, float cb, int n2, float (&u)[8][2]) {
    asm volatile("" : "+v"(n2));
#pragma unroll
    for (int r = 0; r < 8; ++r)
#pragma unroll
        for (int b = 0; b < 2; ++b) { const int t = n2 + 512 * r, row = b * SEQ + t;
            float a = cb + w1 * plane[row];
            if (t > 0) a += w0 * plane[row - 1];
            if (t < SEQ - 1) a += w2 * plane[row + 1];
            u[r][b] = a; }
}
__device__ __forceinline__ void hyena_fft(LAS unsigned char* lds, int layer, int G, const int wave_s) {
    FRESH_IDS; FRESH_KP;
    unsigned char* ws = Pp->ws;
    const bf16_t* PHY = (const bf16_t*)(ws + WS_PHY); float* ZT = (float*)(ws + WS_SSHY);
    const f32x2* TF = (const f32x2*)(ws + WS_FLT) + (size_t)layer * HY * SEQ; const f32x2* TB = (const f32x2*)(ws + WS_FLT) + (size_t)(DEPTH + layer) * HY * SEQ;
    const float* cw = Pp->in[9] + (size_t)layer * 3 * 3 * HY; const float* cb = Pp->in[10] + (size_t)layer * 3 * HY; const float* fbias = Pp->in[17] + (size_t)layer * 2 * HY;
    LAS f32x2* Db = (LAS f32x2*)lds; LAS f32x2* Fb = Db + FPAD;
    LAS float* pl0 = (LAS float*)lds; LAS float* pl1 = pl0 + 2 * SEQ;
    const int n2 = tid;
    for (int unit = blockIdx.x; unit < HY / 4; unit += G) {
#pragma nounroll
        for (int jc = 0; jc < 4; ++jc) { const int c = 4 * unit + jc;
            WG_SYNC();
            { f32x2 x[16]; const f32x2* tf = TF + (size_t)c * SEQ; const f32x2* tb = TB + (size_t)c * SEQ;
#pragma unroll
              for (int r = 0; r < 8; ++r) x[r] = tf[n2 + 512 * r];
#pragma unroll
              for (int r = 8; r < 16; ++r) { const int l = FN - 512 * r - n2; x[r] = l < SEQ ? tb[l] : (f32x2){0.f, 0.f}; }
              __builtin_amdgcn_sched_barrier(0); fft_fwd1(x, Fb, n2); __builtin_amdgcn_sched_barrier(0); }
            hy_stage(pl0, PHY, 2 * (HY / 4) + unit, jc, tid); __builtin_amdgcn_sched_barrier(0); hy_stage(pl1, PHY, unit, jc, tid); __builtin_amdgcn_sched_barrier(0);
            WG_SYNC();
            float uz[8][2], ux[8][2];
            hy_sconv(pl0, cw[2 * HY + c], cw[3 * HY + 2 * HY + c], cw[6 * HY + 2 * HY + c], cb[2 * HY + c], n2, uz);
            __builtin_amdgcn_sched_barrier(0); hy_sconv(pl1, cw[c], cw[3 * HY + c], cw[6 * HY + c], cb[c], n2, ux); __builtin_amdgcn_sched_barrier(0);
            fft_fwd2(Fb, tid); __builtin_amdgcn_sched_barrier(0);
            WG_SYNC();
            fft_fwd3(Fb, tid); __builtin_amdgcn_sched_barrier(0);
            f32x2 x[16];
#pragma unroll
            for (int r = 0; r < 8; ++r) { x[r] = (f32x2){uz[r][0], uz[r][1]}; x[r + 8] = (f32x2){0.f, 0.f}; }
            fft_fwd1(x, Db, n2); WG_SYNC(); fft_fwd2(Db, tid); WG_SYNC(); fft_mid<0>(Db, Fb, tid); WG_SYNC(); fft_inv2(Db, tid); WG_SYNC(); fft_inv1(x, Db, n2);
            { const float fb0 = fbias[c];
#pragma unroll
              for (int r = 0; r < 8; ++r) { uz[r][0] = ux[r][0] * (x[r].x + fb0 * uz[r][0]); uz[r][1] = ux[r][1] * (x[r].y + fb0 * uz[r][1]); } }
            WG_SYNC();
            hy_stage(pl0, PHY, (HY / 4) + unit, jc, tid);
            WG_SYNC();
            hy_sconv(pl0, cw[HY + c], cw[3 * HY + HY + c], cw[6 * HY + HY + c], cb[HY + c], n2, ux);
            WG_SYNC();
#pragma unroll
            for (int r = 0; r < 8; ++r) { x[r] = (f32x2){uz[r][0], uz[r][1]}; x[r + 8] = (f32x2){0.f, 0.f}; }
            fft_fwd1(x, Db, n2); WG_SYNC(); fft_fwd2(Db, tid); WG_SYNC(); fft_mid<1>(Db, Fb, tid); WG_SYNC(); fft_inv2(Db, tid); WG_SYNC(); fft_inv1(x, Db, n2);
            { const float fb1 = fbias[HY + c]; float* zo = ZT + (size_t)c * MT;
#pragma unroll
              for (int r = 0; r < 8; ++r) { const int t = n2 + 512 * r;
                  zo[t] = ux[r][0] * (x[r].x + fb1 * uz[r][0]); zo[SEQ + t] = ux[r][1] * (x[r].y + fb1 * uz[r][1]); } }
        }
    }
    WG_SYNC();
}

using f32x16 = __attribute__((ext_vector_type(16))) float;
using s16x4 = __attribute__((ext_vector_type(4))) short;
using bf16x8 = pg8::bf16x8;
#define AT_KSWZ(row, colB) ((row) * 256 + ((colB) ^ (((row) & 7) << 4)))
__device__ __forceinline__ int crow(int r, int hi) { return (r & 3) + 8 * (r >> 2) + 4 * hi; }
__device__ __forceinline__ unsigned cvtpk(float lo, float hi) { unsigned r; asm volatile("v_cvt_pk_bf16_f32 %0, %1, %2" : "=v"(r) : "v"(lo), "v"(hi)); return r; }
__device__ __forceinline__ int v_st(int k, int c) { const int kk = (k & ~0xC) | ((k & 4) << 1) | ((k & 8) >> 1); return ((kk >> 3) * 4 + (c >> 5)) * 512 + ((kk & 7) * 32 + (c & 31)) * 2; }
__device__ __forceinline__ int v_rd_base(int lane) { return ((lane & 3) << 3) | (((lane >> 2) & 3) << 6) | (((lane >> 4) & 1) << 5) | (((lane >> 5) & 1) << 8); }
constexpr int v_rd_off(int d0, int ks, int half) { return d0 * 512 + ks * 4096 + half * 2048; }
template <int OFF> __device__ __forceinline__ s16x4 tr_read(int vb) { s16x4 r; asm volatile("ds_read_b64_tr_b16 %0, %1 offset:%2" : "=&v"(r) : "v"(vb), "i"(OFF) : "memory"); return r; }
template <int D0> __device__ __forceinline__ void pv_one(f32x16& od, int vb, bf16x8 pa0, bf16x8 pa1) {
    const s16x4 l0 = tr_read<v_rd_off(D0, 0, 0)>(vb), h0 = tr_read<v_rd_off(D0, 0, 1)>(vb), l1 = tr_read<v_rd_off(D0, 1, 0)>(vb), h1 = tr_read<v_rd_off(D0, 1, 1)>(vb);
    asm volatile("s_waitcnt lgkmcnt(0)" ::: "memory"); __builtin_amdgcn_sched_barrier(0);
#define AT_PK(L, H) (bf16x8){L[0], L[1], L[2], L[3], H[0], H[1], H[2], H[3]}
    od = __builtin_amdgcn_mfma_f32_32x32x16_bf16(pa0, AT_PK(l0, h0), od, 0, 0, 0);
    od = __builtin_amdgcn_mfma_f32_32x32x16_bf16(pa1, AT_PK(l1, h1), od, 0, 0, 0);
#undef AT_PK
}
constexpr int AT_BUF = 32768;
constexpr int AT_SCR = 8 * 32 * 272;
constexpr int AT_XA = AT_SCR + 2048;
constexpr int AT_XH = AT_XA + 1024;
constexpr int AT_OST = 0;
__device__ __forceinline__ void attn_mfma(LAS unsigned char* lds, int layer, int G, const int wave_s) {
    FRESH_IDS; FRESH_KP;
    unsigned char* ws = Pp->ws;
    const bf16_t* Q = (const bf16_t*)(ws + WS_Q); const bf16_t* Kb = (const bf16_t*)(ws + WS_K); const bf16_t* Vb = (const bf16_t*)(ws + WS_V);
    bf16_t* YM = (bf16_t*)(ws + WS_YM); const float* ZT = (const float*)(ws + WS_SSHY);
    const float* gat = Pp->in[20] + layer * ATTW; const float* ghy = Pp->in[19] + layer * HY;
    const int r32 = lane & 31, hi = lane >> 5, h = wave, kv = h >> 2;
    const float sk = Pp->in[18][layer * NH + h] * LOG2E;
    const unsigned lbase = (unsigned)(uintptr_t)lds;
    LAS float* al_l = (LAS float*)(lds + AT_SCR) + wave * 64; LAS float* li_l = al_l + 32;
    LAS float* xa = (LAS float*)(lds + AT_XA); LAS float* xh = (LAS float*)(lds + AT_XH);
    const int sr = tid >> 4, sc = (tid & 15) * 8;
    const int vst = v_st(sr, sc), kst = AT_KSWZ(sr, sc * 2);
    const int nunits = layer == DEPTH - 1 ? ML / 32 : MT / 32;
    for (int unit = blockIdx.x; unit < nunits; unit += G) {
        const bool isc = unit >= ML / 32;
        int b, q0, rowbase;
        if (!isc) { b = unit >> 7; q0 = (unit & 127) * 32; rowbase = b * SEQ + q0; } else { const int u = unit - ML / 32; b = u >> 3; q0 = (u & 7) * 32; rowbase = ML + b * CTX + q0; }
        int t_lo = 0, nw = 0;
        if (!isc) { t_lo = q0 < 128 ? (128 - q0) / 32 : 0; const int t_hi = (SEQ + 96 - q0) / 32 < 8 ? (SEQ + 96 - q0) / 32 : 8; nw = t_hi - t_lo + 1; }
        const int NT = nw + CTX / 32;
        bf16x8 qr[8];
        { const bf16_t* qp = Q + (size_t)(rowbase + r32) * ATTW + h * HD + hi * 8;
#pragma unroll
          for (int d0 = 0; d0 < 8; ++d0) qr[d0] = *(const bf16x8*)(qp + d0 * 16); }
        float m_reg = sk, l_reg = 1.0f; f32x16 o[4];
#pragma unroll
        for (int d = 0; d < 4; ++d)
#pragma unroll
            for (int r = 0; r < 16; ++r) o[d][r] = 0.f;
        bf16x8 s_k0, s_k1, s_v0, s_v1;
#define AT_KEYROW(i) ((i) < nw ? b * SEQ + q0 - 128 + 32 * (t_lo + (i)) : ML + b * CTX + 32 * ((i) - nw))
#define AT_SLOAD(i) do { const size_t kr_ = (size_t)(AT_KEYROW(i) + sr) * KVW + sc; s_k0 = *(const bf16x8*)(Kb + kr_); s_k1 = *(const bf16x8*)(Kb + kr_ + HD); s_v0 = *(const bf16x8*)(Vb + kr_); s_v1 = *(const bf16x8*)(Vb + kr_ + HD); } while (0)
#define AT_SWRITE(bf) do { LAS unsigned char* sb_ = lds + (bf) * AT_BUF; *(LAS bf16x8*)(sb_ + kst) = s_k0; *(LAS bf16x8*)(sb_ + 8192 + kst) = s_k1; *(LAS bf16x8*)(sb_ + 16384 + vst) = s_v0; *(LAS bf16x8*)(sb_ + 24576 + vst) = s_v1; } while (0)
        __syncthreads();
        AT_SLOAD(0); AT_SWRITE(0);
        __syncthreads();
#pragma nounroll
        for (int i = 0; i < NT; ++i) {
            const int bf = i & 1;
            if (i + 1 < NT) AT_SLOAD(i + 1);
            f32x16 p0;
#pragma unroll
            for (int r = 0; r < 16; ++r) p0[r] = 0.f;
            { const LAS unsigned char* Ks = lds + bf * AT_BUF + kv * 8192;
#pragma unroll
              for (int d0 = 0; d0 < 8; ++d0) { const int cb = (d0 * 16 + hi * 8) * 2; const bf16x8 kf = *(const LAS bf16x8*)(Ks + AT_KSWZ(r32, cb));
                  p0 = __builtin_amdgcn_mfma_f32_32x32x16_bf16(kf, qr[d0], p0, 0, 0, 0); } }
            if (i < nw) { const int t = t_lo + i;
                if (t == 0) {
#pragma unroll
                    for (int r = 0; r < 16; ++r) if (crow(r, hi) < r32) p0[r] = -1.0e30f; }
                else if (t == 8) {
#pragma unroll
                    for (int r = 0; r < 16; ++r) if (crow(r, hi) > r32) p0[r] = -1.0e30f; } }
            float pmax = p0[0];
#pragma unroll
            for (int r = 1; r < 16; ++r) pmax = fmaxf(pmax, p0[r]);
            { auto rr = __builtin_amdgcn_permlane32_swap(__float_as_uint(pmax), __float_as_uint(pmax), false, false); pmax = fmaxf(__uint_as_float(rr[0]), __uint_as_float(rr[1])); }
            const float mn = fmaxf(m_reg, pmax), alpha = __builtin_amdgcn_exp2f(m_reg - mn); m_reg = mn;
            float ps = 0.f;
#pragma unroll
            for (int r = 0; r < 16; ++r) { p0[r] = __builtin_amdgcn_exp2f(p0[r] - mn); ps += p0[r]; }
            { auto rr = __builtin_amdgcn_permlane32_swap(__float_as_uint(ps), __float_as_uint(ps), false, false); ps = __uint_as_float(rr[0]) + __uint_as_float(rr[1]); }
            l_reg = l_reg * alpha + ps;
            if (__any(alpha < 1.f)) { if (hi == 0) al_l[r32] = alpha; asm volatile("s_waitcnt lgkmcnt(0)" ::: "memory");
#pragma unroll
                for (int d = 0; d < 4; ++d)
#pragma unroll
                    for (int r = 0; r < 16; ++r) o[d][r] *= al_l[crow(r, hi)]; }
            bf16x8 pa0, pa1;
#define AT_PK4(P, BASE, OUT) do { unsigned a0 = cvtpk(P[BASE + 0], P[BASE + 1]), a1 = cvtpk(P[BASE + 2], P[BASE + 3]); unsigned b0 = cvtpk(P[BASE + 4], P[BASE + 5]), b1 = cvtpk(P[BASE + 6], P[BASE + 7]); \
    auto r0 = __builtin_amdgcn_permlane32_swap(a0, b0, false, false); auto r1 = __builtin_amdgcn_permlane32_swap(a1, b1, false, false); u32x4 w = {r0[0], r1[0], r0[1], r1[1]}; OUT = *reinterpret_cast<bf16x8*>(&w); } while (0)
            AT_PK4(p0, 0, pa0); AT_PK4(p0, 8, pa1);
#undef AT_PK4
            { const int vb = (int)(lbase + bf * AT_BUF + 16384 + kv * 8192) + v_rd_base(lane);
              pv_one<0>(o[0], vb, pa0, pa1); pv_one<1>(o[1], vb, pa0, pa1); pv_one<2>(o[2], vb, pa0, pa1); pv_one<3>(o[3], vb, pa0, pa1); }
            if (i + 1 < NT) AT_SWRITE(bf ^ 1);
            __syncthreads();
        }
#undef AT_SLOAD
#undef AT_SWRITE
#undef AT_KEYROW
        if (hi == 0) li_l[r32] = l_reg; asm volatile("s_waitcnt lgkmcnt(0)" ::: "memory");
        float part[16];
#pragma unroll
        for (int r = 0; r < 16; ++r) { const float rl = __builtin_amdgcn_rcpf(li_l[crow(r, hi)]); float s = 0.f;
#pragma unroll
            for (int d = 0; d < 4; ++d) { o[d][r] *= rl; s += o[d][r] * o[d][r]; }
#pragma unroll
            for (int m = 1; m < 32; m <<= 1) s += __shfl_xor(s, m);
            part[r] = s; }
        if (r32 == 0) {
#pragma unroll
            for (int r = 0; r < 16; ++r) xa[wave * 32 + crow(r, hi)] = part[r]; }
        const int cgp = wave * 2 + hi, c0 = cgp * 64;
        float zv[64]; float sh = 0.f;
        { const float* zp = ZT + (size_t)c0 * MT + rowbase + r32;
#pragma unroll
          for (int j = 0; j < 64; ++j) { zv[j] = zp[(size_t)j * MT]; sh += zv[j] * zv[j]; } }
        xh[cgp * 32 + r32] = sh;
        __syncthreads();
        float ta = 0.f, th = 0.f;
#pragma unroll
        for (int w = 0; w < 8; ++w) ta += xa[w * 32 + r32];
#pragma unroll
        for (int g = 0; g < 16; ++g) th += xh[g * 32 + r32];
        const float ra = 1.0f / sqrtf(ta * (1.0f / ATTW) + EPS), rh = 1.0f / sqrtf(th * (1.0f / HY) + EPS);
        { bf16_t* yp = YM + (size_t)(rowbase + r32) * D + c0;
#pragma unroll
          for (int j = 0; j < 64; j += 8) { const f32x4 g0 = *(const f32x4*)(ghy + c0 + j), g1 = *(const f32x4*)(ghy + c0 + j + 4);
              u32x4 w; w.x = pk2(zv[j] * rh * g0[0], zv[j + 1] * rh * g0[1]); w.y = pk2(zv[j + 2] * rh * g0[2], zv[j + 3] * rh * g0[3]);
              w.z = pk2(zv[j + 4] * rh * g1[0], zv[j + 5] * rh * g1[1]); w.w = pk2(zv[j + 6] * rh * g1[2], zv[j + 7] * rh * g1[3]);
              *(u32x4*)(yp + j) = w; } }
        if (hi == 0) al_l[r32] = ra; asm volatile("s_waitcnt lgkmcnt(0)" ::: "memory");
        { LAS unsigned char* ost = lds + AT_OST + wave * (32 * 272);
          float gc[4];
#pragma unroll
          for (int d = 0; d < 4; ++d) gc[d] = gat[h * HD + 32 * d + r32];
#pragma unroll
          for (int r = 0; r < 16; ++r) { const int q = crow(r, hi); const float rq = al_l[q];
#pragma unroll
              for (int d = 0; d < 4; ++d) *(LAS bf16_t*)(ost + q * 272 + (32 * d + r32) * 2) = (bf16_t)f2bf(o[d][r] * rq * gc[d]); }
          asm volatile("s_waitcnt lgkmcnt(0)" ::: "memory");
#pragma unroll
          for (int k = 0; k < 8; ++k) { const int q = k * 4 + (lane >> 4), ch = lane & 15;
              const u32x4 v = *(const LAS u32x4*)(ost + q * 272 + ch * 16);
              *(u32x4*)(YM + (size_t)(rowbase + q) * D + HY + h * HD + ch * 8) = v; } }
    }
    __syncthreads();
}

__device__ __forceinline__ void final_norm(int G, const int wave_s) {
    FRESH_IDS; FRESH_KP;
    unsigned char* ws = Pp->ws; const int gw = blockIdx.x * NWAVES + wave, NGW = G * NWAVES;
    const float* X = (const float*)(ws + WS_X); const float* SSQ = (const float*)(ws + WS_SSQ); const float* g = Pp->in[25];
    for (int row = gw; row < ML; row += NGW) {
        const float s = wave_sum(lane < 32 ? SSQ[((size_t)(lane >> 2) * MT + row) * 4 + (lane & 3)] : 0.f);
        const float r = 1.0f / sqrtf(s * (1.0f / D) + EPS);
#pragma unroll
        for (int j = 0; j < 8; ++j) { const int c = lane * 4 + 256 * j; const f32x4 x = *(const f32x4*)(X + (size_t)row * D + c), gg = *(const f32x4*)(g + c);
            *(f32x4*)(Pp->out + (size_t)row * D + c) = x * r * gg; }
    }
}

constexpr int NPHASE = 3 + 6 * DEPTH + 1;
__global__ void __launch_bounds__(NTHR, 2) mk_fwd(Params P) {
    extern __shared__ __attribute__((aligned(16))) unsigned char lds_raw[];
    LAS unsigned char* lds = (LAS unsigned char*)lds_raw;
    const int tid = threadIdx.x, G = gridDim.x, wave_s = __builtin_amdgcn_readfirstlane(tid >> 6);
    unsigned char* ws; int lo, hi; { FRESH_KP; ws = Pp->ws; lo = Pp->ph_lo; hi = Pp->ph_hi; }
    volatile LAS unsigned* MISC = (volatile LAS unsigned*)(lds + MISC_OFF);
    for (int u = tid; u < (LDS_BYTES - RING_BYTES) / 4; u += NTHR) ((LAS unsigned*)(lds + RING_BYTES))[u] = 0u;
    __syncthreads();
    XcdBarrier bar = xcd_barrier_post((unsigned*)(ws + WS_CTL) + CW_BAR, MISC + 8);
#define IN(k) (lo <= (k) && (k) < hi)
#define SEAM(k) do { if (IN(k) && IN((k) + 1)) xcd_barrier(bar, wave_s); } while (0)

    if (IN(0)) { p0a(lds, G, wave_s); } SEAM(0);
    if (IN(1)) { p0b(G, wave_s); } SEAM(1);
    if (IN(2)) { p0c(lds, G, wave_s); } SEAM(2);

    for (int layer = 0; layer < DEPTH; ++layer) {
        const int pb = 3 + 6 * layer;
#define WSL FRESH_KP; unsigned char* w = Pp->ws; const float* MODL = (const float*)(w + WS_MOD) + (size_t)layer * 3 * 6 * D; (void)MODL
        if (IN(pb)) {
            WSL;
            pg8::Gemm g{(const bf16_t*)(w + WS_AN), (const bf16_t*)(w + WS_WIN) + (size_t)layer * INW * D, MT, INW, D, D, D};
            pg8::StaticOrder S; S.init(MT, INW, G, (int)blockIdx.x);
            EpiIn E{(const float*)(w + WS_SSQ), (const float*)(w + WS_SHWIN) + (size_t)layer * 3 * INW, (bf16_t*)(w + WS_PHY), (bf16_t*)(w + WS_Q), (bf16_t*)(w + WS_K), (bf16_t*)(w + WS_V), (const float*)(w + WS_ROPE)};
            pg8::gemm_phase<EpiIn, pg8::StaticOrder, true, true>(lds, g, S, E, wave_s);
        }
        SEAM(pb);
        if (IN(pb + 1)) {
            hyena_fft(lds, layer, G, wave_s);
            if (layer != DEPTH - 1) hyena_direct<CTX>(lds, layer, G, ML, wave_s);
        }
        SEAM(pb + 1);
        if (IN(pb + 2)) {
            attn_mfma(lds, layer, G, wave_s);
        }
        SEAM(pb + 2);
        if (IN(pb + 3)) {
            WSL;
            pg8::Gemm g{(const bf16_t*)(w + WS_YM), (const bf16_t*)(w + WS_WOUT) + (size_t)layer * D * D, MT, D, D, D, D};
            pg8::StaticOrder S; S.init(MT, D, G, (int)blockIdx.x);
            EpiResid E{(float*)(w + WS_X), MODL + 2 * D, (const float*)(w + WS_GMV) + ((size_t)layer * 2 + 1) * 3 * D, (bf16_t*)(w + WS_AN), (float*)(w + WS_SSQ)};
            pg8::gemm_phase<EpiResid, pg8::StaticOrder, true, true>(lds, g, S, E, wave_s);
        }
        SEAM(pb + 3);
        if (IN(pb + 4)) {
            WSL;
            pg8::Gemm g{(const bf16_t*)(w + WS_AN), (const bf16_t*)(w + WS_WGU) + (size_t)layer * GU * D, MT, GU, D, D, D};
            pg8::StaticOrder S; S.init(MT, GU, G, (int)blockIdx.x);
            EpiGU E{(const float*)(w + WS_SSQ), (const float*)(w + WS_SHWGU) + (size_t)layer * 3 * GU, (bf16_t*)(w + WS_HB)};
            pg8::gemm_phase<EpiGU, pg8::StaticOrder, true, true>(lds, g, S, E, wave_s);
        }
        SEAM(pb + 4);
        if (IN(pb + 5)) {
            WSL;
            pg8::Gemm g{(const bf16_t*)(w + WS_HB), (const bf16_t*)(w + WS_WD) + (size_t)layer * D * FF, MT, D, FF, FF, FF};
            pg8::StaticOrder S; S.init(MT, D, G, (int)blockIdx.x);
            EpiResid E{(float*)(w + WS_X), MODL + 5 * D, layer + 1 < DEPTH ? (const float*)(w + WS_GMV) + ((size_t)(layer + 1) * 2 + 0) * 3 * D : nullptr, (bf16_t*)(w + WS_AN), (float*)(w + WS_SSQ)};
            pg8::gemm_phase<EpiResid, pg8::StaticOrder, true, true>(lds, g, S, E, wave_s);
        }
        SEAM(pb + 5);
    }
    if (IN(NPHASE - 1)) final_norm(G, wave_s);
#undef IN
#undef SEAM
}
}

#ifndef MK_N_LAUNCHES
#define MK_N_LAUNCHES 1
#endif
extern "C" void kernel_launch(void* const* d_in, const int* in_sizes, int n_in, void* d_out, int out_size, void* d_ws, size_t ws_size, hipStream_t stream) {
    using namespace mk;
    static int grid = 0;
    if (grid == 0) {
        if (n_in != 26 || ws_size < WS_END) { fprintf(stderr, "kernel_launch: need 26 inputs and %zu bytes of workspace (got %d, %zu)\n", (size_t)WS_END, n_in, ws_size); grid = -1; return; }
        int dev = 0, cus = 0, per_cu = 0;
        if (hipGetDevice(&dev) != hipSuccess || hipDeviceGetAttribute(&cus, hipDeviceAttributeMultiprocessorCount, dev) != hipSuccess) { grid = -1; return; }
        if (hipFuncSetAttribute((const void*)mk_fwd, hipFuncAttributeMaxDynamicSharedMemorySize, LDS_BYTES) != hipSuccess) { fprintf(stderr, "kernel_launch: hipFuncSetAttribute failed\n"); grid = -1; return; }
        if (hipOccupancyMaxActiveBlocksPerMultiprocessor(&per_cu, (const void*)mk_fwd, NTHR, LDS_BYTES) != hipSuccess || per_cu < 1) { fprintf(stderr, "kernel_launch: occupancy query says %d\n", per_cu); }
        (void)hipGetLastError();
        grid = cus;
    }
    if (grid < 0) return;
    (void)hipMemsetAsync((char*)d_ws + WS_CTL, 0, CTL_BYTES, stream);
    Params p{};
    for (int i = 0; i < 26; ++i) p.in[i] = (const float*)d_in[i];
    p.out = (float*)d_out; p.ws = (unsigned char*)d_ws;
#if MK_N_LAUNCHES == 1
    p.ph_lo = 0; p.ph_hi = NPHASE;
    hipLaunchKernelGGL(mk_fwd, dim3(grid), dim3(NTHR), LDS_BYTES, stream, p);
#else
    for (int ph = 0; ph < NPHASE; ++ph) { p.ph_lo = ph; p.ph_hi = ph + 1; hipLaunchKernelGGL(mk_fwd, dim3(grid), dim3(NTHR), LDS_BYTES, stream, p); }
#endif
}
```

Measured before the change: 5.852 ms.

## Split context rows into dedicated small GEMMs, MFMA Hyena filter MLP, skip unused last-layer context

The output-projection and down-projection GEMMs now cover only latent rows. The 512 context rows go through a new split-K MFMA small GEMM with its own residual epilogue, which writes a separate column-blocked sum-of-squares buffer. The last layer skips context work in the gate/up GEMM. The Hyena implicit-filter final layer is recast as a bf16 MFMA over a pre-transposed weight copy, with bf16 hidden activations and exp2. Modulation vectors are also hoisted into registers in the shift-fold loop. REP/live debug hooks for timing repeated phases are added but stay off by default. Risks include bf16 precision loss in the filter MLP and extra workspace and complexity.

```diff
diff --git a/kernel.hip b/kernel.hip
--- a/kernel.hip
+++ b/kernel.hip
@@ -244,7 +244,8 @@
 constexpr size_t WS_X = CTL_BYTES;
 constexpr size_t WS_AN = WS_X + al((size_t)MT * D * 4);
 constexpr size_t WS_SSQ = WS_AN + al((size_t)MT * D * 2);
-constexpr size_t WS_PHY = WS_SSQ + al((size_t)MT * 32 * 4);
+constexpr size_t WS_SSQC = WS_SSQ + al((size_t)MT * 32 * 4);
+constexpr size_t WS_PHY = WS_SSQC + al((size_t)32 * MC * 4);
 constexpr size_t WS_Q = WS_PHY + al((size_t)3 * HY * MT * 2);
 constexpr size_t WS_K = WS_Q + al((size_t)MT * ATTW * 2);
 constexpr size_t WS_V = WS_K + al((size_t)MT * KVW * 2);
@@ -257,6 +258,7 @@
 constexpr size_t WS_SHWIN = WS_GMV + al((size_t)DEPTH * 2 * 3 * D * 4);
 constexpr size_t WS_SHWGU = WS_SHWIN + al((size_t)DEPTH * 3 * INW * 4);
 constexpr size_t WS_HIDL = WS_SHWGU + al((size_t)DEPTH * 3 * GU * 4);
+constexpr size_t WS_W3T = WS_HIDL + al((size_t)DEPTH * SEQ * FH * 2);
 constexpr size_t WS_HIDC = WS_HIDL + al((size_t)DEPTH * SEQ * FH * 4);
 constexpr size_t WS_ROPE = WS_HIDC + al((size_t)DEPTH * CTX * FH * 4);
 constexpr size_t WS_FLT = WS_ROPE + al((size_t)64 * 32 * 2 * 4);
@@ -299,14 +301,19 @@
 typedef __attribute__((address_space(4))) const Params* KP;
 #define FRESH_KP KP Pp; { unsigned long long ki_ = (unsigned long long)__builtin_amdgcn_kernarg_segment_ptr(); asm volatile("" : "+s"(ki_)); Pp = (KP)ki_; }
 
-__device__ __forceinline__ void load_rstd8(const float* ssq, int row0, int fq, float (&rs)[2][4]) {
+__device__ __forceinline__ void load_rstd8(const float* ssq, const float* ssqc, int row0, int fq, float (&rs)[2][4]) {
+    const bool isc = row0 >= ML;
 #pragma unroll
     for (int ai = 0; ai < 2; ++ai)
 #pragma unroll
         for (int m = 0; m < 4; ++m) {
             const int row = row0 + ai * HALF + m * 16;
-            const f32x4 a = *(const f32x4*)(ssq + ((size_t)(2 * fq) * MT + row) * 4), b = *(const f32x4*)(ssq + ((size_t)(2 * fq + 1) * MT + row) * 4);
-            float s = ((a[0] + a[1]) + (a[2] + a[3])) + ((b[0] + b[1]) + (b[2] + b[3]));
+            float s;
+            if (!isc) { const f32x4 a = *(const f32x4*)(ssq + ((size_t)(2 * fq) * MT + row) * 4), b = *(const f32x4*)(ssq + ((size_t)(2 * fq + 1) * MT + row) * 4);
+                s = ((a[0] + a[1]) + (a[2] + a[3])) + ((b[0] + b[1]) + (b[2] + b[3])); }
+            else { s = 0.f;
+#pragma unroll
+                for (int j = 0; j < 8; ++j) s += ssqc[(size_t)(fq * 8 + j) * MC + (row - ML)]; }
             s += __shfl_xor(s, 16); s += __shfl_xor(s, 32);
             rs[ai][m] = 1.0f / sqrtf(s * (1.0f / D) + EPS);
         }
@@ -314,12 +321,12 @@
 
 struct EpiIn {
     static constexpr bool PERM = true, AFTER_DRAIN = false;
-    const float* ssq; const float* shw;
+    const float* ssq; const float* ssqc; const float* shw;
     bf16_t* PHY; bf16_t* Q; bf16_t* Kb; bf16_t* Vb; const float* rope;
     __device__ __forceinline__ void operator()(const f32x4 (&acc)[2][2][4][2], const Unit& u, int wr, int wc, int fr_, int fq_) const {
         int fr = fr_, fq = fq_; asm volatile("" : "+v"(fr), "+v"(fq));
         const int row0 = u.pm * BM + wr * 64 + fr, v = vec_of_panel(u.pm);
-        float rs[2][4]; load_rstd8(ssq, row0, fq, rs);
+        float rs[2][4]; load_rstd8(ssq, ssqc, row0, fq, rs);
         const int cpos = wc * 32 + 8 * fq;
         const int colb = u.pn * BM + cpos;
         f32x4 sh[2][2];
@@ -400,7 +407,7 @@
 
 struct EpiResid {
     static constexpr bool PERM = true, AFTER_DRAIN = false;
-    float* X; const float* gate; const float* gnext  ; bf16_t* AN; float* ssq;
+    float* X; const float* gate; const float* gnext  ; bf16_t* AN; float* ssq; int live;
     __device__ __forceinline__ void operator()(const f32x4 (&acc)[2][2][4][2], const Unit& u, int wr, int wc, int fr_, int fq_) const {
         int fr = fr_, fq = fq_; asm volatile("" : "+v"(fr), "+v"(fq));
         const int row0 = u.pm * BM + wr * 64 + fr, v = vec_of_panel(u.pm);
@@ -419,24 +426,24 @@
 #pragma unroll
                 for (int bj = 0; bj < 2; ++bj) { f32x4 x[2];
 #pragma unroll
-                    for (int n = 0; n < 2; ++n) { f32x4* px = (f32x4*)(xr + bj * HALF + 4 * n); x[n] = *px + gt[bj][n] * acc[ai][bj][m][n]; *px = x[n];
+                    for (int n = 0; n < 2; ++n) { f32x4* px = (f32x4*)(xr + bj * HALF + 4 * n); x[n] = *px + gt[bj][n] * acc[ai][bj][m][n]; if (live) *px = x[n];
                         s += (x[n][0] * x[n][0] + x[n][1] * x[n][1]) + (x[n][2] * x[n][2] + x[n][3] * x[n][3]); }
-                    if (gnext) { const f32x4 a = x[0] * gn[bj][0], b = x[1] * gn[bj][1];
+                    if (gnext && live) { const f32x4 a = x[0] * gn[bj][0], b = x[1] * gn[bj][1];
                         u32x4 w; w.x = pk2(a[0], a[1]); w.y = pk2(a[2], a[3]); w.z = pk2(b[0], b[1]); w.w = pk2(b[2], b[3]);
                         *(u32x4*)(AN + (size_t)row * D + colb + bj * HALF) = w; } }
                 s += __shfl_xor(s, 16); s += __shfl_xor(s, 32);
-                if (fq == 0) ssq[((size_t)u.pn * MT + row) * 4 + wc] = s; }
+                if (fq == 0 && live) ssq[((size_t)u.pn * MT + row) * 4 + wc] = s; }
     }
 };
 
 struct EpiGU {
     static constexpr bool PERM = true, AFTER_DRAIN = false;
-    const float* ssq; const float* shw;
+    const float* ssq; const float* ssqc; const float* shw;
     bf16_t* HB;
     __device__ __forceinline__ void operator()(const f32x4 (&acc)[2][2][4][2], const Unit& u, int wr, int wc, int fr_, int fq_) const {
         int fr = fr_, fq = fq_; asm volatile("" : "+v"(fr), "+v"(fq));
         const int row0 = u.pm * BM + wr * 64 + fr, v = vec_of_panel(u.pm);
-        float rs[2][4]; load_rstd8(ssq, row0, fq, rs);
+        float rs[2][4]; load_rstd8(ssq, ssqc, row0, fq, rs);
         const int colb = u.pn * BM + wc * 32 + 8 * fq;
         f32x4 sh[2][2];
 #pragma unroll
@@ -517,8 +524,18 @@
           const float h1 = sinf(fr[lane] * a);
           float c = b2[lane];
           for (int j = 0; j < FH; ++j) c += __shfl(h1, j) * w2[j * FH + lane];
-          float* dst = isc ? (float*)(ws + WS_HIDC) + ((size_t)layer * CTX + l) * FH : (float*)(ws + WS_HIDL) + ((size_t)layer * SEQ + l) * FH;
-          dst[lane] = sinf(fr[lane] * c); } }
+          bf16_t* dst = isc ? (bf16_t*)(ws + WS_HIDC) + ((size_t)layer * CTX + l) * FH : (bf16_t*)(ws + WS_HIDL) + ((size_t)layer * SEQ + l) * FH;
+          dst[lane] = (bf16_t)f2bf(sinf(fr[lane] * c)); } }
+    { for (int it = gw; it < DEPTH * 64; it += NGW) { const int layer = it >> 6, np = (it & 63) * 64 + lane;
+          const int j = (np & 1) * 2048 + ((np >> 1) & 1) * 1024 + (np >> 2);
+          const float* w3 = Pp->in[15] + (size_t)layer * FH * 4096 + j;
+          bf16_t* dst = (bf16_t*)(ws + WS_W3T) + ((size_t)layer * 4096 + np) * FH;
+#pragma unroll
+          for (int k8 = 0; k8 < 8; ++k8) { float v[8];
+#pragma unroll
+              for (int e = 0; e < 8; ++e) v[e] = w3[(size_t)(k8 * 8 + e) * 4096];
+              u32x4 w; w.x = pk2(v[0], v[1]); w.y = pk2(v[2], v[3]); w.z = pk2(v[4], v[5]); w.w = pk2(v[6], v[7]);
+              *(u32x4*)(dst + k8 * 8) = w; } } }
     { LAS float* scr = (LAS float*)(lds + wave * 8704);
       constexpr int I_IN = (D / 64) * (INW / 32), I_OUT = (D / 64) * (D / 32), I_G = (D / 64) * (FF / 32), I_D = (FF / 64) * (D / 32);
       constexpr int PER = I_IN + I_OUT + 2 * I_G + I_D;
@@ -557,6 +574,11 @@
           const bf16_t* wbase = isin ? (const bf16_t*)(ws + WS_WIN) + ((size_t)layer * INW + r0) * D : (const bf16_t*)(ws + WS_WGU) + ((size_t)layer * GU + (r0 - INW)) * D;
           const float* sh = MOD + (size_t)layer * 3 * 6 * D + (isin ? 0 : 3) * D;
           float k0 = 0.f, k1 = 0.f, k2 = 0.f;
+          float s0[32], s1[32], s2[32];
+#pragma unroll
+          for (int j = 0; j < 4; ++j)
+#pragma unroll
+              for (int e = 0; e < 8; ++e) { const int k = lane * 8 + 512 * j + e; s0[j * 8 + e] = sh[k]; s1[j * 8 + e] = sh[6 * D + k]; s2[j * 8 + e] = sh[12 * D + k]; }
 #pragma nounroll
           for (int rr = 0; rr < 32; ++rr) { const bf16_t* wrow = wbase + (size_t)rr * D;
               float a0 = 0.f, a1 = 0.f, a2 = 0.f;
@@ -564,54 +586,60 @@
               for (int j = 0; j < 4; ++j) { const int k = lane * 8 + 512 * j; const u32x4 w = *(const u32x4*)(wrow + k);
                   const float wf[8] = {bf_lo(w.x), bf_hi(w.x), bf_lo(w.y), bf_hi(w.y), bf_lo(w.z), bf_hi(w.z), bf_lo(w.w), bf_hi(w.w)};
 #pragma unroll
-                  for (int e = 0; e < 8; ++e) { a0 += wf[e] * sh[k + e]; a1 += wf[e] * sh[6 * D + k + e]; a2 += wf[e] * sh[12 * D + k + e]; } }
+                  for (int e = 0; e < 8; ++e) { a0 += wf[e] * s0[j * 8 + e]; a1 += wf[e] * s1[j * 8 + e]; a2 += wf[e] * s2[j * 8 + e]; } }
               a0 = wave_sum(a0); a1 = wave_sum(a1); a2 = wave_sum(a2);
               if (lane == rr) { k0 = a0; k1 = a1; k2 = a2; } }
           if (lane < 32) { float* o = isin ? (float*)(ws + WS_SHWIN) + (size_t)layer * 3 * INW + r0 + lane : (float*)(ws + WS_SHWGU) + (size_t)layer * 3 * GU + (r0 - INW) + lane;
               const int st = isin ? INW : GU; o[0] = k0; o[st] = k1; o[2 * st] = k2; } } }
-    { const float* X = (const float*)(ws + WS_X); bf16_t* AN = (bf16_t*)(ws + WS_AN); float* SSQ = (float*)(ws + WS_SSQ);
-      for (int row = gw; row < MT; row += NGW) { const int v = vec_of_row(row); const float* xr = X + (size_t)row * D; float s = 0.f;
-#pragma unroll
-          for (int j = 0; j < 4; ++j) { const int c = lane * 8 + 512 * j; const f32x4 a = *(const f32x4*)(xr + c), b = *(const f32x4*)(xr + c + 4);
-              s += (a[0] * a[0] + a[1] * a[1]) + (a[2] * a[2] + a[3] * a[3]) + (b[0] * b[0] + b[1] * b[1]) + (b[2] * b[2] + b[3] * b[3]);
-              float gm[8];
-#pragma unroll
-              for (int e = 0; e < 8; ++e) gm[e] = Pp->in[4][c + e] * (1.0f + MOD[(size_t)v * 6 * D + 1 * D + c + e]);
-              u32x4 w; w.x = pk2(a[0] * gm[0], a[1] * gm[1]); w.y = pk2(a[2] * gm[2], a[3] * gm[3]); w.z = pk2(b[0] * gm[4], b[1] * gm[5]); w.w = pk2(b[2] * gm[6], b[3] * gm[7]);
-              *(u32x4*)(AN + (size_t)row * D + c) = w; }
-          s = wave_sum(s);
-          if (lane < 32) SSQ[((size_t)(lane >> 2) * MT + row) * 4 + (lane & 3)] = lane == 0 ? s : 0.f; } }
-    { constexpr int CB = HY / 8, IT_L = (SEQ / 512) * CB, IT_C = CB, PER = IT_L + IT_C;
-      for (int it = blockIdx.x; it < DEPTH * PER; it += G) {
+    { const float* X = (const float*)(ws + WS_X); bf16_t* AN = (bf16_t*)(ws + WS_AN); float* SSQ = (float*)(ws + WS_SSQ); float* SSQC = (float*)(ws + WS_SSQC);
+      for (int it = gw; it < ML + MC / 32; it += NGW) { const bool grp = it >= ML; const int rowb = grp ? ML + (it - ML) * 32 : it, nr = grp ? 32 : 1; float keep = 0.f;
+#pragma nounroll
+          for (int rr = 0; rr < nr; ++rr) { const int row = rowb + rr, v = vec_of_row(row); const float* xr = X + (size_t)row * D; float s = 0.f;
+#pragma unroll
+              for (int j = 0; j < 4; ++j) { const int c = lane * 8 + 512 * j; const f32x4 a = *(const f32x4*)(xr + c), b = *(const f32x4*)(xr + c + 4);
+                  s += (a[0] * a[0] + a[1] * a[1]) + (a[2] * a[2] + a[3] * a[3]) + (b[0] * b[0] + b[1] * b[1]) + (b[2] * b[2] + b[3] * b[3]);
+                  float gm[8];
+#pragma unroll
+                  for (int e = 0; e < 8; ++e) gm[e] = Pp->in[4][c + e] * (1.0f + MOD[(size_t)v * 6 * D + 1 * D + c + e]);
+                  u32x4 w; w.x = pk2(a[0] * gm[0], a[1] * gm[1]); w.y = pk2(a[2] * gm[2], a[3] * gm[3]); w.z = pk2(b[0] * gm[4], b[1] * gm[5]); w.w = pk2(b[2] * gm[6], b[3] * gm[7]);
+                  *(u32x4*)(AN + (size_t)row * D + c) = w; }
+              s = wave_sum(s);
+              if (!grp) { if (lane < 32) SSQ[((size_t)(lane >> 2) * MT + row) * 4 + (lane & 3)] = lane == 0 ? s : 0.f; }
+              else if (lane == rr) keep = s; }
+          if (grp && lane < 32) { const int r0 = rowb - ML;
+#pragma nounroll
+              for (int cb = 0; cb < 32; ++cb) SSQC[(size_t)cb * MC + r0 + lane] = cb == 0 ? keep : 0.f; } } }
+    { typedef float f32x16_ __attribute__((ext_vector_type(16)));
+      const int r32 = lane & 31, hi = lane >> 5;
+      constexpr int IT_L = 128 * 8, IT_C = 128, PER = IT_L + IT_C;
+      for (int it = gw; it < DEPTH * PER; it += NGW) {
           const int layer = it / PER; int r = it % PER; const bool isc = r >= IT_L; if (isc) r -= IT_L;
-          const int cb = r % CB, lb = r / CB, c0 = cb * 8, L = isc ? CTX : SEQ, l = lb * 512 + tid;
-          const float* w3 = Pp->in[15] + (size_t)layer * FH * 4096 + c0;
-          if (l < L) {
-              const float* hp = (isc ? (const float*)(ws + WS_HIDC) + ((size_t)layer * CTX + l) * FH : (const float*)(ws + WS_HIDL) + ((size_t)layer * SEQ + l) * FH);
-              float acc[4][8];
-#pragma unroll
-              for (int od = 0; od < 4; ++od)
-#pragma unroll
-                  for (int e = 0; e < 8; ++e) acc[od][e] = 0.f;
+          const int nb = r & 127, lc = r >> 7, L = isc ? CTX : SEQ, nlb = isc ? 8 : 16;
+          const bf16_t* arow = (const bf16_t*)(ws + WS_W3T) + ((size_t)layer * 4096 + nb * 32 + r32) * FH + hi * 8;
+          pg8::bf16x8 a[4];
+#pragma unroll
+          for (int s = 0; s < 4; ++s) a[s] = *(const pg8::bf16x8*)(arow + 16 * s);
+          const bf16_t* hb = isc ? (const bf16_t*)(ws + WS_HIDC) + (size_t)layer * CTX * FH : (const bf16_t*)(ws + WS_HIDL) + (size_t)layer * SEQ * FH;
+          f32x2* tf = isc ? (f32x2*)(ws + WS_FLTC) + (size_t)layer * HY * CTX : (f32x2*)(ws + WS_FLT) + (size_t)layer * HY * SEQ;
+          f32x2* tb = isc ? (f32x2*)(ws + WS_FLTC) + (size_t)(DEPTH + layer) * HY * CTX : (f32x2*)(ws + WS_FLT) + (size_t)(DEPTH + layer) * HY * SEQ;
+          float dl[8];
+#pragma unroll
+          for (int rp = 0; rp < 8; ++rp) { const int c = (nb * 32 + (2 * (rp & 1)) + 8 * (rp >> 1) + 4 * hi) >> 2;
+              dl[rp] = fabsf(-3.0701134573253945f + (float)c * ((-15.350567286626973f + 3.0701134573253945f) / 1023.f)) * LOG2E; }
 #pragma nounroll
-              for (int k4 = 0; k4 < 16; ++k4) { const f32x4 h4 = *(const f32x4*)(hp + 4 * k4);
-#pragma unroll
-                  for (int kk = 0; kk < 4; ++kk) { const float* wk = w3 + (size_t)(4 * k4 + kk) * 4096;
-#pragma unroll
-                      for (int od = 0; od < 4; ++od)
-#pragma unroll
-                          for (int e = 0; e < 8; ++e) acc[od][e] += h4[kk] * wk[od * 1024 + e]; } }
+          for (int lb = 0; lb < nlb; ++lb) { const int l = (lc * 16 + lb) * 32 + r32;
+              const bf16_t* brow = hb + (size_t)l * FH + hi * 8;
+              f32x16_ acc;
+#pragma unroll
+              for (int q = 0; q < 16; ++q) acc[q] = 0.f;
+#pragma unroll
+              for (int s = 0; s < 4; ++s) acc = __builtin_amdgcn_mfma_f32_32x32x16_bf16(a[s], *(const pg8::bf16x8*)(brow + 16 * s), acc, 0, 0, 0);
               const float t = (float)l / (float)(L - 1);
-              f32x2* tf = isc ? (f32x2*)(ws + WS_FLTC) + (size_t)layer * HY * CTX : (f32x2*)(ws + WS_FLT) + (size_t)layer * HY * SEQ;
-              f32x2* tb = isc ? (f32x2*)(ws + WS_FLTC) + (size_t)(DEPTH + layer) * HY * CTX : (f32x2*)(ws + WS_FLT) + (size_t)(DEPTH + layer) * HY * SEQ;
-#pragma unroll
-              for (int e = 0; e < 8; ++e) { const int c = c0 + e;
-                  const float dmin = -3.0701134573253945f, dmax = -15.350567286626973f;
-                  const float delta = fabsf(dmin + (float)c * ((dmax - dmin) / 1023.f));
-                  const float wdw = expf(-t * delta);
-                  tf[(size_t)c * L + l] = (f32x2){acc[0][e] * wdw, acc[2][e] * wdw};
-                  tb[(size_t)c * L + l] = l == 0 ? (f32x2){0.f, 0.f} : (f32x2){acc[1][e] * wdw, acc[3][e] * wdw}; }
-          } } }
+#pragma unroll
+              for (int rp = 0; rp < 8; ++rp) { const int rr = 2 * rp, n = nb * 32 + (rr & 3) + 8 * (rr >> 2) + 4 * hi, c = n >> 2, d = (n >> 1) & 1;
+                  const float wdw = __builtin_amdgcn_exp2f(-t * dl[rp]);
+                  f32x2 v = {acc[rr] * wdw, acc[rr + 1] * wdw};
+                  if (d == 0) tf[(size_t)c * L + l] = v; else tb[(size_t)c * L + l] = l == 0 ? (f32x2){0.f, 0.f} : v; } } } }
 }
 
 __device__ __forceinline__ void attn_simple(LAS unsigned char* lds, int layer, int G, int nrows, const int wave_s) {
@@ -1056,6 +1084,69 @@
     __syncthreads();
 }
 
+
+#define CS_KSWZ(row, colB) ((row) * 256 + ((colB) ^ (((row) & 7) << 4)))
+template <int K>
+__device__ __forceinline__ void ctx_small_gemm(LAS unsigned char* lds, const bf16_t* A, int lda, const bf16_t* Bt, int ldb, float* X, const float* gate, const float* gnext, bf16_t* AN, float* ssqc, int G, const int wave_s, const int live = 1) {
+    FRESH_IDS;
+    typedef float f32x16_ __attribute__((ext_vector_type(16)));
+    constexpr int NCH = K / 128, SLOT = 32768;
+    static_assert(NCH >= 4, "ring depth");
+    const int r32 = lane & 31, hi = lane >> 5, wm = wave & 1, wn = (wave >> 1) & 1, wk = wave >> 2;
+    LAS float* red = (LAS float*)lds;
+    LAS float* rsum = (LAS float*)(lds + 16384);
+    for (int tile = blockIdx.x; tile < (MC / 64) * (D / 64); tile += G) {
+        const int rb = tile >> 5, cb = 4 * (tile & 7) + ((tile >> 3) & 3);
+        const char* asrc[2]; const char* bsrc[2];
+#pragma unroll
+        for (int j = 0; j < 2; ++j) { const int pos = j * 8192 + wave * 1024 + lane * 16, row = pos >> 8, colB = (pos & 255) ^ ((row & 7) << 4);
+            asrc[j] = (const char*)(A + (size_t)(rb * 64 + row) * lda) + colB; bsrc[j] = (const char*)(Bt + (size_t)(cb * 64 + row) * ldb) + colB; }
+#define CS_ISSUE(ch) do { LAS unsigned char* sl_ = lds + ((ch) & 3) * SLOT + wave * 1024; \
+        __builtin_amdgcn_global_load_lds((const unsigned*)(asrc[0] + (size_t)(ch) * 256), (LAS unsigned*)(sl_), 16, 0, 0); \
+        __builtin_amdgcn_global_load_lds((const unsigned*)(asrc[1] + (size_t)(ch) * 256), (LAS unsigned*)(sl_ + 8192), 16, 0, 0); \
+        __builtin_amdgcn_global_load_lds((const unsigned*)(bsrc[0] + (size_t)(ch) * 256), (LAS unsigned*)(sl_ + 16384), 16, 0, 0); \
+        __builtin_amdgcn_global_load_lds((const unsigned*)(bsrc[1] + (size_t)(ch) * 256), (LAS unsigned*)(sl_ + 24576), 16, 0, 0); } while (0)
+        __syncthreads();
+        CS_ISSUE(0); CS_ISSUE(1); CS_ISSUE(2);
+        f32x16_ acc;
+#pragma unroll
+        for (int q = 0; q < 16; ++q) acc[q] = 0.f;
+        const int aoff = CS_KSWZ(wm * 32 + r32, (wk * 64 + hi * 8) * 2), boff = 16384 + CS_KSWZ(wn * 32 + r32, (wk * 64 + hi * 8) * 2);
+#pragma nounroll
+        for (int i = 0; i < NCH; ++i) {
+            if (i + 2 < NCH) asm volatile("s_waitcnt vmcnt(8)" ::: "memory"); else if (i + 1 < NCH) asm volatile("s_waitcnt vmcnt(4)" ::: "memory"); else asm volatile("s_waitcnt vmcnt(0)" ::: "memory");
+            __builtin_amdgcn_s_barrier(); asm volatile("" ::: "memory");
+            if (i + 3 < NCH) CS_ISSUE(i + 3);
+            const LAS unsigned char* sl = lds + (i & 3) * SLOT;
+            pg8::bf16x8 a[4], b[4];
+#pragma unroll
+            for (int s = 0; s < 4; ++s) { a[s] = *(const LAS pg8::bf16x8*)(sl + (aoff ^ (s << 5))); b[s] = *(const LAS pg8::bf16x8*)(sl + (boff ^ (s << 5))); }
+#pragma unroll
+            for (int s = 0; s < 4; ++s) acc = __builtin_amdgcn_mfma_f32_32x32x16_bf16(a[s], b[s], acc, 0, 0, 0);
+        }
+#undef CS_ISSUE
+        __syncthreads();
+        if (wk == 1) {
+#pragma unroll
+            for (int q = 0; q < 16; ++q) red[((wm * 2 + wn) * 16 + q) * 64 + lane] = acc[q]; }
+        __syncthreads();
+        if (wk == 0) {
+            const int col = cb * 64 + wn * 32 + r32; const float gt = gate[col], gn = gnext ? gnext[col] : 0.f;
+#pragma unroll
+            for (int q = 0; q < 16; ++q) { const int rloc = wm * 32 + (q & 3) + 8 * (q >> 2) + 4 * hi, row = rb * 64 + rloc;
+                const float x = X[(size_t)row * D + col] + gt * (acc[q] + red[((wm * 2 + wn) * 16 + q) * 64 + lane]);
+                if (live) X[(size_t)row * D + col] = x;
+                if (gnext && live) AN[(size_t)row * D + col] = (bf16_t)f2bf(x * gn);
+                float s = x * x;
+#pragma unroll
+                for (int m = 1; m < 32; m <<= 1) s += __shfl_xor(s, m);
+                if (r32 == 0) rsum[wn * 64 + rloc] = s; } }
+        __syncthreads();
+        if (wave == 0 && live) ssqc[(size_t)cb * MC + rb * 64 + lane] = rsum[lane] + rsum[64 + lane];
+    }
+    __syncthreads();
+}
+
 __device__ __forceinline__ void final_norm(int G, const int wave_s) {
     FRESH_IDS; FRESH_KP;
     unsigned char* ws = Pp->ws; const int gw = blockIdx.x * NWAVES + wave, NGW = G * NWAVES;
@@ -1069,6 +1160,10 @@
     }
 }
 
+#ifndef MK_REP
+#define MK_REP -1
+#endif
+#define REP(k) _Pragma("unroll") for (int rep_ = 0; rep_ < (MK_REP == (k) ? 2 : 1); ++rep_)
 constexpr int NPHASE = 3 + 6 * DEPTH + 1;
 __global__ void __launch_bounds__(NTHR, 2) mk_fwd(Params P) {
     extern __shared__ __attribute__((aligned(16))) unsigned char lds_raw[];
@@ -1082,52 +1177,64 @@
 #define IN(k) (lo <= (k) && (k) < hi)
 #define SEAM(k) do { if (IN(k) && IN((k) + 1)) xcd_barrier(bar, wave_s); } while (0)
 
-    if (IN(0)) { p0a(lds, G, wave_s); } SEAM(0);
+    if (IN(0)) { REP(100) p0a(lds, G, wave_s); } SEAM(0);
     if (IN(1)) { p0b(G, wave_s); } SEAM(1);
-    if (IN(2)) { p0c(lds, G, wave_s); } SEAM(2);
+    if (IN(2)) { REP(102) p0c(lds, G, wave_s); } SEAM(2);
 
     for (int layer = 0; layer < DEPTH; ++layer) {
         const int pb = 3 + 6 * layer;
 #define WSL FRESH_KP; unsigned char* w = Pp->ws; const float* MODL = (const float*)(w + WS_MOD) + (size_t)layer * 3 * 6 * D; (void)MODL
-        if (IN(pb)) {
+        if (IN(pb)) REP(1) {
             WSL;
             pg8::Gemm g{(const bf16_t*)(w + WS_AN), (const bf16_t*)(w + WS_WIN) + (size_t)layer * INW * D, MT, INW, D, D, D};
             pg8::StaticOrder S; S.init(MT, INW, G, (int)blockIdx.x);
-            EpiIn E{(const float*)(w + WS_SSQ), (const float*)(w + WS_SHWIN) + (size_t)layer * 3 * INW, (bf16_t*)(w + WS_PHY), (bf16_t*)(w + WS_Q), (bf16_t*)(w + WS_K), (bf16_t*)(w + WS_V), (const float*)(w + WS_ROPE)};
+            EpiIn E{(const float*)(w + WS_SSQ), (const float*)(w + WS_SSQC), (const float*)(w + WS_SHWIN) + (size_t)layer * 3 * INW, (bf16_t*)(w + WS_PHY), (bf16_t*)(w + WS_Q), (bf16_t*)(w + WS_K), (bf16_t*)(w + WS_V), (const float*)(w + WS_ROPE)};
             pg8::gemm_phase<EpiIn, pg8::StaticOrder, true, true>(lds, g, S, E, wave_s);
         }
         SEAM(pb);
-        if (IN(pb + 1)) {
+        if (IN(pb + 1)) REP(2) {
             hyena_fft(lds, layer, G, wave_s);
             if (layer != DEPTH - 1) hyena_direct<CTX>(lds, layer, G, ML, wave_s);
         }
         SEAM(pb + 1);
-        if (IN(pb + 2)) {
+        if (IN(pb + 2)) REP(3) {
             attn_mfma(lds, layer, G, wave_s);
         }
         SEAM(pb + 2);
         if (IN(pb + 3)) {
             WSL;
-            pg8::Gemm g{(const bf16_t*)(w + WS_YM), (const bf16_t*)(w + WS_WOUT) + (size_t)layer * D * D, MT, D, D, D, D};
-            pg8::StaticOrder S; S.init(MT, D, G, (int)blockIdx.x);
-            EpiResid E{(float*)(w + WS_X), MODL + 2 * D, (const float*)(w + WS_GMV) + ((size_t)layer * 2 + 1) * 3 * D, (bf16_t*)(w + WS_AN), (float*)(w + WS_SSQ)};
+            pg8::Gemm g{(const bf16_t*)(w + WS_YM), (const bf16_t*)(w + WS_WOUT) + (size_t)layer * D * D, ML, D, D, D, D};
+            pg8::StaticOrder S; S.init(ML, D, G, (int)blockIdx.x);
+            EpiResid E{(float*)(w + WS_X), MODL + 2 * D, (const float*)(w + WS_GMV) + ((size_t)layer * 2 + 1) * 3 * D, (bf16_t*)(w + WS_AN), (float*)(w + WS_SSQ), 1};
+            if (MK_REP == 4) { EpiResid Ed = E; Ed.live = lo > 1000; pg8::gemm_phase<EpiResid, pg8::StaticOrder, true, true>(lds, g, S, Ed, wave_s); }
             pg8::gemm_phase<EpiResid, pg8::StaticOrder, true, true>(lds, g, S, E, wave_s);
+            if (layer != DEPTH - 1)
+                ctx_small_gemm<D>(lds, (const bf16_t*)(w + WS_YM) + (size_t)ML * D, D, (const bf16_t*)(w + WS_WOUT) + (size_t)layer * D * D, D, (float*)(w + WS_X) + (size_t)ML * D,
+                                  MODL + 2 * D + 2 * 6 * D, (const float*)(w + WS_GMV) + ((size_t)layer * 2 + 1) * 3 * D + 2 * D, (bf16_t*)(w + WS_AN) + (size_t)ML * D, (float*)(w + WS_SSQC), G, wave_s);
         }
         SEAM(pb + 3);
-        if (IN(pb + 4)) {
+        if (IN(pb + 4)) REP(5) {
             WSL;
-            pg8::Gemm g{(const bf16_t*)(w + WS_AN), (const bf16_t*)(w + WS_WGU) + (size_t)layer * GU * D, MT, GU, D, D, D};
-            pg8::StaticOrder S; S.init(MT, GU, G, (int)blockIdx.x);
-            EpiGU E{(const float*)(w + WS_SSQ), (const float*)(w + WS_SHWGU) + (size_t)layer * 3 * GU, (bf16_t*)(w + WS_HB)};
+            const int mrows = layer == DEPTH - 1 ? ML : MT;
+            pg8::Gemm g{(const bf16_t*)(w + WS_AN), (const bf16_t*)(w + WS_WGU) + (size_t)layer * GU * D, mrows, GU, D, D, D};
+            pg8::StaticOrder S; S.init(mrows, GU, G, (int)blockIdx.x);
+            EpiGU E{(const float*)(w + WS_SSQ), (const float*)(w + WS_SSQC), (const float*)(w + WS_SHWGU) + (size_t)layer * 3 * GU, (bf16_t*)(w + WS_HB)};
             pg8::gemm_phase<EpiGU, pg8::StaticOrder, true, true>(lds, g, S, E, wave_s);
         }
         SEAM(pb + 4);
         if (IN(pb + 5)) {
             WSL;
-            pg8::Gemm g{(const bf16_t*)(w + WS_HB), (const bf16_t*)(w + WS_WD) + (size_t)layer * D * FF, MT, D, FF, FF, FF};
-            pg8::StaticOrder S; S.init(MT, D, G, (int)blockIdx.x);
-            EpiResid E{(float*)(w + WS_X), MODL + 5 * D, layer + 1 < DEPTH ? (const float*)(w + WS_GMV) + ((size_t)(layer + 1) * 2 + 0) * 3 * D : nullptr, (bf16_t*)(w + WS_AN), (float*)(w + WS_SSQ)};
+            pg8::Gemm g{(const bf16_t*)(w + WS_HB), (const bf16_t*)(w + WS_WD) + (size_t)layer * D * FF, ML, D, FF, FF, FF};
+            pg8::StaticOrder S; S.init(ML, D, G, (int)blockIdx.x);
+            EpiResid E{(float*)(w + WS_X), MODL + 5 * D, layer + 1 < DEPTH ? (const float*)(w + WS_GMV) + ((size_t)(layer + 1) * 2 + 0) * 3 * D : nullptr, (bf16_t*)(w + WS_AN), (float*)(w + WS_SSQ), 1};
+            if (MK_REP == 6) { EpiResid Ed = E; Ed.live = lo > 1000; pg8::gemm_phase<EpiResid, pg8::StaticOrder, true, true>(lds, g, S, Ed, wave_s); }
             pg8::gemm_phase<EpiResid, pg8::StaticOrder, true, true>(lds, g, S, E, wave_s);
+            if (layer != DEPTH - 1)
+                ctx_small_gemm<FF>(lds, (const bf16_t*)(w + WS_HB) + (size_t)ML * FF, FF, (const bf16_t*)(w + WS_WD) + (size_t)layer * D * FF, FF, (float*)(w + WS_X) + (size_t)ML * D,
+                                   MODL + 5 * D + 2 * 6 * D, (const float*)(w + WS_GMV) + ((size_t)(layer + 1) * 2 + 0) * 3 * D + 2 * D, (bf16_t*)(w + WS_AN) + (size_t)ML * D, (float*)(w + WS_SSQC), G, wave_s);
+            if (MK_REP == 7 && layer != DEPTH - 1)
+                ctx_small_gemm<FF>(lds, (const bf16_t*)(w + WS_HB) + (size_t)ML * FF, FF, (const bf16_t*)(w + WS_WD) + (size_t)layer * D * FF, FF, (float*)(w + WS_X) + (size_t)ML * D,
+                                   MODL + 5 * D + 2 * 6 * D, (const float*)(w + WS_GMV) + ((size_t)(layer + 1) * 2 + 0) * 3 * D + 2 * D, (bf16_t*)(w + WS_AN) + (size_t)ML * D, (float*)(w + WS_SSQC), G, wave_s, lo > 1000);
         }
         SEAM(pb + 5);
     }
```

Measured after the change: 5.216 ms. -10.9%, faster.
